# Performance work log

Hardware: AMD Instinct MI355X
Metric: run time of the kernel (lower is better)

The kernel has to match this reference:

```python
"""Hybrid bidirectional diffusion / flow-matching backbone over latent tokens with an un-noised context prefix.

Inputs:
  x      (BATCH, SEQ, D_MODEL)      noisy latent tokens, flattened grid: row = t // GRID_W, col = t % GRID_W
  c      (BATCH, D_MODEL)           per-sample conditioning (timestep + pooled condition)
  ctx    (BATCH, CTX_LEN, D_MODEL)  context tokens (no grid, no position)
  c_ctx  (D_MODEL,)                 learned conditioning vector used for the context tokens
  plus per-layer weights (stacked over even / odd layers).
Even layers: GQA (per-head q/k RMSNorm, 2-D axial rotary) and MLA (low-rank q and kv, decoupled
  2-D axial rotary key) as parallel head groups of one combined input projection.
Odd layers: bidirectional chunked GLA (low-rank forget gates, one scan per direction) and FNet-style
  2-D Fourier mixing of channel groups, as parallel groups of one combined input projection.
Every branch output is multiplied by a SiLU gate path, concatenated, and sent through one output projection.
Output: (BATCH, SEQ, D_MODEL) latent stream after the final RMSNorm.
"""
import jax
import jax.numpy as jnp
from jax import lax
import numpy as np

D_MODEL = 4096
BATCH = 2
SEQ = 8192
DEPTH = 2

GRID_W = 64
CTX_LEN = 256
ROPE_THETA = 10000.0
Q_BLOCK = 128
EPS = 1e-6

GQA_HEADS = 16
GQA_KV_HEADS = 4
GQA_HEAD_DIM = 128
MLA_HEADS = 16
MLA_Q_LORA = 1024
MLA_KV_LORA = 512
MLA_NOPE = 128
MLA_ROPE = 64
MLA_V = 128
ATT_MIX = GQA_HEADS * GQA_HEAD_DIM + MLA_HEADS * MLA_V
ATT_SIZES = [GQA_HEADS * GQA_HEAD_DIM, GQA_KV_HEADS * GQA_HEAD_DIM, GQA_KV_HEADS * GQA_HEAD_DIM,
             MLA_Q_LORA, MLA_KV_LORA, MLA_ROPE]
ATT_IN = sum(ATT_SIZES) + ATT_MIX

GLA_HEADS = 6
GLA_DK = 256
GLA_DV = 512
GLA_GATE_RANK = 16
GLA_GATE_TAU = 16.0
GLA_CHUNK = 64
FNET_GROUPS = 4
FNET_DIM = 256
REC_MIX = GLA_HEADS * GLA_DV + FNET_GROUPS * FNET_DIM
REC_SIZES = [GLA_HEADS * GLA_DK, GLA_HEADS * GLA_DK, GLA_HEADS * GLA_DV,
             GLA_GATE_RANK, GLA_GATE_RANK, FNET_GROUPS * FNET_DIM]
REC_IN = sum(REC_SIZES) + REC_MIX

N_EVEN = (DEPTH + 1) // 2
N_ODD = DEPTH // 2


F32 = jnp.float32


def rms_norm(x, g):
    xf = x.astype(F32)
    y = xf * lax.rsqrt(jnp.mean(xf * xf, axis=-1, keepdims=True) + EPS)
    return (y * g.astype(F32)).astype(x.dtype)


def split_cols(p, sizes):
    return jnp.split(p, [int(s) for s in np.cumsum(sizes)], axis=-1)


def axial_rope(n, rot_dim):
    rows = n // GRID_W
    row = jnp.repeat(jnp.arange(rows, dtype=F32), GRID_W)
    col = jnp.tile(jnp.arange(GRID_W, dtype=F32), rows)
    quarter = rot_dim // 4
    inv_freq = ROPE_THETA ** (-jnp.arange(quarter, dtype=F32) / quarter)
    ang = jnp.concatenate([row[:, None] * inv_freq, col[:, None] * inv_freq], axis=-1)
    return jnp.cos(ang), jnp.sin(ang)


def apply_rope(x, rope):
    if rope is None:
        return x
    cos, sin = rope
    cos = cos[None, :, None, :]
    sin = sin[None, :, None, :]
    x1, x2 = jnp.split(x.astype(F32), 2, axis=-1)
    return jnp.concatenate([x1 * cos - x2 * sin, x1 * sin + x2 * cos], axis=-1).astype(x.dtype)


def block_attention(q, k, v, scale):
    b, sq, hkv, grp, dh = q.shape
    nb = sq // Q_BLOCK
    qb = q.reshape(b, nb, Q_BLOCK, hkv, grp, dh).transpose(1, 0, 2, 3, 4, 5)

    def one_block(qblk):
        s = jnp.einsum('bqhgd,bkhd->bhgqk', qblk, k, preferred_element_type=F32) * scale
        p = jax.nn.softmax(s, axis=-1).astype(v.dtype)
        return jnp.einsum('bhgqk,bkhd->bqhgd', p, v)

    o = lax.map(one_block, qb)
    return o.transpose(1, 0, 2, 3, 4, 5).reshape(b, sq, hkv * grp * v.shape[-1])


def attn_prep(h, w_in, qn_g, kn_g, cq_g, ckv_g, w_uq, w_ukv, rope_a, rope_b):
    b, s, _ = h.shape
    qa, ka, va, cq, ckv, kr, gate = split_cols(h @ w_in, ATT_SIZES)
    qa = apply_rope(rms_norm(qa.reshape(b, s, GQA_HEADS, GQA_HEAD_DIM), qn_g), rope_a)
    ka = apply_rope(rms_norm(ka.reshape(b, s, GQA_KV_HEADS, GQA_HEAD_DIM), kn_g), rope_a)
    va = va.reshape(b, s, GQA_KV_HEADS, GQA_HEAD_DIM)
    qb = (rms_norm(cq, cq_g) @ w_uq).reshape(b, s, MLA_HEADS, MLA_NOPE + MLA_ROPE)
    qb = jnp.concatenate([qb[..., :MLA_NOPE], apply_rope(qb[..., MLA_NOPE:], rope_b)], axis=-1)
    kv = (rms_norm(ckv, ckv_g) @ w_ukv).reshape(b, s, MLA_HEADS, MLA_NOPE + MLA_V)
    kr = apply_rope(kr.reshape(b, s, 1, MLA_ROPE), rope_b)
    kb = jnp.concatenate([kv[..., :MLA_NOPE], jnp.broadcast_to(kr, (b, s, MLA_HEADS, MLA_ROPE))], axis=-1)
    vb = kv[..., MLA_NOPE:]
    return qa, ka, va, qb, kb, vb, gate


def attn_mixer(h_lat, h_ctx, w_in, qn_g, kn_g, cq_g, ckv_g, w_uq, w_ukv, w_out, need_ctx):
    n = h_lat.shape[1]
    rope_a = axial_rope(n, GQA_HEAD_DIM)
    rope_b = axial_rope(n, MLA_ROPE)
    qa, ka, va, qb, kb, vb, g = attn_prep(h_lat, w_in, qn_g, kn_g, cq_g, ckv_g, w_uq, w_ukv, rope_a, rope_b)
    qa_c, ka_c, va_c, qb_c, kb_c, vb_c, g_c = attn_prep(h_ctx, w_in, qn_g, kn_g, cq_g, ckv_g, w_uq, w_ukv, None, None)
    group = GQA_HEADS // GQA_KV_HEADS

    def mix(qa, qb, ka, va, kb, vb, g):
        b, s = qa.shape[:2]
        oa = block_attention(qa.reshape(b, s, GQA_KV_HEADS, group, GQA_HEAD_DIM), ka, va, GQA_HEAD_DIM ** -0.5)
        ob = block_attention(qb.reshape(b, s, MLA_HEADS, 1, MLA_NOPE + MLA_ROPE), kb, vb,
                             (MLA_NOPE + MLA_ROPE) ** -0.5)
        y = jnp.concatenate([oa, ob], axis=-1) * jax.nn.silu(g)
        return y @ w_out

    out_lat = mix(qa, qb,
                  jnp.concatenate([ka, ka_c], axis=1), jnp.concatenate([va, va_c], axis=1),
                  jnp.concatenate([kb, kb_c], axis=1), jnp.concatenate([vb, vb_c], axis=1), g)
    out_ctx = mix(qa_c, qb_c, ka_c, va_c, kb_c, vb_c, g_c) if need_ctx else None
    return out_lat, out_ctx


def rec_prep(h, w_in, wg_f, bg_f, wg_b, bg_b):
    b, s, _ = h.shape
    q, k, v, gdf, gdb, u, gate = split_cols(h @ w_in, REC_SIZES)
    q = q.reshape(b, s, GLA_HEADS, GLA_DK) * (GLA_DK ** -0.5)
    k = k.reshape(b, s, GLA_HEADS, GLA_DK)
    v = v.reshape(b, s, GLA_HEADS, GLA_DV)

    def log_gate(gd, w, bias):
        z = (gd @ w + bias).astype(F32)
        return (jax.nn.log_sigmoid(z) / GLA_GATE_TAU).reshape(b, s, GLA_HEADS, GLA_DK)

    lf = log_gate(gdf, wg_f, bg_f)
    lb = log_gate(gdb, wg_b, bg_b)
    u = u.reshape(b, s, FNET_GROUPS, FNET_DIM)
    return q, k, v, lf, lb, u, gate


def gla_scan(q, k, v, lg, s0):
    b, s, h, dk = q.shape
    dv = v.shape[-1]
    nc = s // GLA_CHUNK

    def chunks(t):
        return t.reshape(b, nc, GLA_CHUNK, h, t.shape[-1]).transpose(1, 0, 3, 2, 4)

    mask = jnp.tril(jnp.ones((GLA_CHUNK, GLA_CHUNK), dtype=bool))

    def step(state, inp):
        qc, kc, vc, gc = inp
        qf = qc.astype(F32)
        kf = kc.astype(F32)
        vf = vc.astype(F32)
        cum = jnp.cumsum(gc, axis=2)
        o_inter = jnp.einsum('bhcd,bhde->bhce', qf * jnp.exp(cum), state)
        decay = jnp.exp(jnp.where(mask[:, :, None], cum[:, :, :, None, :] - cum[:, :, None, :, :], -jnp.inf))
        att = jnp.einsum('bhid,bhjd,bhijd->bhij', qf, kf, decay)
        o_intra = jnp.einsum('bhij,bhje->bhie', att, vf)
        last = cum[:, :, -1, :]
        state = jnp.exp(last)[..., None] * state + jnp.einsum(
            'bhcd,bhce->bhde', kf * jnp.exp(last[:, :, None, :] - cum), vf)
        return state, o_inter + o_intra

    state, o = lax.scan(step, s0, (chunks(q), chunks(k), chunks(v), chunks(lg)))
    o = o.transpose(1, 0, 3, 2, 4).reshape(b, s, h, dv).astype(v.dtype)
    return o, state


def gla_bidir(q, k, v, lf, lb, sf0, sb0):
    of, sf = gla_scan(q, k, v, lf, sf0)
    ob, sb = gla_scan(jnp.flip(q, 1), jnp.flip(k, 1), jnp.flip(v, 1), jnp.flip(lb, 1), sb0)
    return of + jnp.flip(ob, 1), sf, sb


def fourier_mix(u):
    return jnp.fft.fft2(u.astype(F32), axes=(1, 3), norm='ortho').real.astype(u.dtype)


def rec_mixer(h_lat, h_ctx, w_in, wg_f, bg_f, wg_b, bg_b, on_g, w_out, need_ctx):
    q, k, v, lf, lb, u, g = rec_prep(h_lat, w_in, wg_f, bg_f, wg_b, bg_b)
    qc, kc, vc, lfc, lbc, uc, gc = rec_prep(h_ctx, w_in, wg_f, bg_f, wg_b, bg_b)
    zero = jnp.zeros((h_ctx.shape[0], GLA_HEADS, GLA_DK, GLA_DV), F32)
    o_ctx, s_f, s_b = gla_bidir(qc, kc, vc, lfc, lbc, zero, zero)
    o_lat, _, _ = gla_bidir(q, k, v, lf, lb, s_f, s_b)

    def finish(o, u, g):
        b, s = o.shape[:2]
        o = rms_norm(o, on_g).reshape(b, s, GLA_HEADS * GLA_DV)
        f = fourier_mix(u).reshape(b, s, FNET_GROUPS * FNET_DIM)
        return (jnp.concatenate([o, f], axis=-1) * jax.nn.silu(g)) @ w_out

    out_lat = finish(o_lat, u, g)
    out_ctx = finish(o_ctx, uc, gc) if need_ctx else None
    return out_lat, out_ctx


def setup_inputs(seed: int = 0) -> dict:
    key = jax.random.key(seed)
    ks = iter(jax.random.split(key, 32))
    D = D_MODEL

    def nrm(shape, std):
        return jax.random.normal(next(ks), shape, jnp.float32) * std

    def gain(shape):
        return 1.0 + nrm(shape, 0.02)

    return {
        'x': nrm((BATCH, SEQ, D), 1.0),
        'c': nrm((BATCH, D), 1.0),
        'ctx': nrm((BATCH, CTX_LEN, D), 1.0),
        'c_ctx': nrm((D,), 1.0),
        'norm_g': gain((DEPTH, D)),
        'ada_w': nrm((DEPTH, D, 3 * D), 0.5 * D ** -0.5),
        'ada_b': nrm((DEPTH, 3 * D), 0.02),
        'att_w_in': nrm((N_EVEN, D, ATT_IN), D ** -0.5),
        'att_qn_g': gain((N_EVEN, GQA_HEAD_DIM)),
        'att_kn_g': gain((N_EVEN, GQA_HEAD_DIM)),
        'mla_cq_g': gain((N_EVEN, MLA_Q_LORA)),
        'mla_ckv_g': gain((N_EVEN, MLA_KV_LORA)),
        'mla_w_uq': nrm((N_EVEN, MLA_Q_LORA, MLA_HEADS * (MLA_NOPE + MLA_ROPE)), MLA_Q_LORA ** -0.5),
        'mla_w_ukv': nrm((N_EVEN, MLA_KV_LORA, MLA_HEADS * (MLA_NOPE + MLA_V)), MLA_KV_LORA ** -0.5),
        'att_w_out': nrm((N_EVEN, ATT_MIX, D), ATT_MIX ** -0.5),
        'rec_w_in': nrm((N_ODD, D, REC_IN), D ** -0.5),
        'gla_wg_f': nrm((N_ODD, GLA_GATE_RANK, GLA_HEADS * GLA_DK), GLA_GATE_RANK ** -0.5),
        'gla_bg_f': nrm((N_ODD, GLA_HEADS * GLA_DK), 0.1),
        'gla_wg_b': nrm((N_ODD, GLA_GATE_RANK, GLA_HEADS * GLA_DK), GLA_GATE_RANK ** -0.5),
        'gla_bg_b': nrm((N_ODD, GLA_HEADS * GLA_DK), 0.1),
        'gla_on_g': gain((N_ODD, GLA_DV)),
        'rec_w_out': nrm((N_ODD, REC_MIX, D), REC_MIX ** -0.5),
        'final_g': gain((D,)),
    }


def reference(x, c, ctx, c_ctx, norm_g, ada_w, ada_b, att_w_in, att_qn_g, att_kn_g, mla_cq_g, mla_ckv_g,
              mla_w_uq, mla_w_ukv, att_w_out, rec_w_in, gla_wg_f, gla_bg_f, gla_wg_b, gla_bg_b, gla_on_g,
              rec_w_out, final_g):
    x_ctx = ctx
    for layer in range(DEPTH):
        need_ctx = layer < DEPTH - 1
        mod = jax.nn.silu(c) @ ada_w[layer] + ada_b[layer]
        shift, scale, gate = jnp.split(mod[:, None, :], 3, axis=-1)
        mod_c = jax.nn.silu(c_ctx) @ ada_w[layer] + ada_b[layer]
        shift_c, scale_c, gate_c = jnp.split(mod_c, 3, axis=-1)
        h = rms_norm(x, norm_g[layer]) * (1.0 + scale) + shift
        hc = rms_norm(x_ctx, norm_g[layer]) * (1.0 + scale_c) + shift_c
        i = layer // 2
        if layer % 2 == 0:
            y, yc = attn_mixer(h, hc, att_w_in[i], att_qn_g[i], att_kn_g[i], mla_cq_g[i], mla_ckv_g[i],
                               mla_w_uq[i], mla_w_ukv[i], att_w_out[i], need_ctx)
        else:
            y, yc = rec_mixer(h, hc, rec_w_in[i], gla_wg_f[i], gla_bg_f[i], gla_wg_b[i], gla_bg_b[i],
                              gla_on_g[i], rec_w_out[i], need_ctx)
        x = x + gate * y
        if need_ctx:
            x_ctx = x_ctx + gate_c * yc
    return rms_norm(x, final_g)
```

## Files before the change

kernel.hip:

```cpp
#define MODE 4
#include <hip/hip_runtime.h>
#include <cstdio>
#include <cstdint>
namespace fk {
#define LAS __attribute__((address_space(3)))
#define GAS __attribute__((address_space(1)))
typedef unsigned short bf16_t;
typedef short bf16x8 __attribute__((ext_vector_type(8)));
typedef short s16x4 __attribute__((ext_vector_type(4)));
typedef float f32x2 __attribute__((ext_vector_type(2)));
typedef float f32x4 __attribute__((ext_vector_type(4)));
typedef float f32x8 __attribute__((ext_vector_type(8)));
typedef float f32x16 __attribute__((ext_vector_type(16)));
typedef unsigned u32x2 __attribute__((ext_vector_type(2)));
typedef unsigned u32x4 __attribute__((ext_vector_type(4)));

constexpr int NWAVES = 8, NTHR = 512;
constexpr int D = 4096, NB = 2, S = 8192, CTX = 256, SB = S + CTX  , M = NB * SB  , NPANEL = M / 256  , PPB = SB / 256  ;
constexpr float EPS = 1e-6f;

__device__ __forceinline__ unsigned cvt_pk_bf16(float lo, float hi) { unsigned r; asm volatile("v_cvt_pk_bf16_f32 %0, %1, %2" : "=v"(r) : "v"(lo), "v"(hi)); return r; }
__device__ __forceinline__ float bf_lo(unsigned w) { return __uint_as_float(w << 16); }
__device__ __forceinline__ float bf_hi(unsigned w) { return __uint_as_float(w & 0xffff0000u); }
__device__ __forceinline__ float bf2f(bf16_t b) { return __uint_as_float(((unsigned)b) << 16); }
__device__ __forceinline__ float fast_silu(float x) { return x * __builtin_amdgcn_rcpf(1.f + __expf(-x)); }
__device__ __forceinline__ float wave_sum(float v) {
#pragma unroll
    for (int o = 1; o < 64; o <<= 1) v += __shfl_xor(v, o);
    return v;
}
#define LDS_WAIT() asm volatile("s_waitcnt lgkmcnt(0)" ::: "memory")
#define VM_WAIT() asm volatile("s_waitcnt vmcnt(0)" ::: "memory")

#define XB_TMO      128
#define XB_XCNT(j)  (256  + 64 * (j))
#define XB_XSUB(j)  (1280 + 64 * (j))
#define XB_XGEN(j)  (2304 + 64 * (j))
#define XB_TOP      3328
#define XB_TOPGEN   3392
#define XCD_BAR_WORDS 3456
#define XB_SPIN_CAP (1u << 24)
__device__ __forceinline__ unsigned xb_ld(unsigned* p)              { return __hip_atomic_load(p, __ATOMIC_RELAXED, __HIP_MEMORY_SCOPE_AGENT); }
__device__ __forceinline__ unsigned xb_add(unsigned* p, unsigned v) { return __hip_atomic_fetch_add(p, v, __ATOMIC_RELAXED, __HIP_MEMORY_SCOPE_AGENT); }
__device__ __forceinline__ unsigned xb_xcc_id() { return (unsigned)__builtin_amdgcn_s_getreg((3 << 11) | 20) & 0xFu; }
#define XB_SPIN(cond, bar) do { unsigned _sp = 0; while (cond) { __builtin_amdgcn_s_sleep(1); \
    if ((++_sp & 255u) == 0u) { if (xb_ld(&(bar)[XB_TMO])) break; if (_sp > XB_SPIN_CAP) { atomicAdd(&(bar)[XB_TMO], 1u); break; } } } } while (0)
struct XcdBarrier { unsigned* bar; unsigned x; volatile LAS unsigned* st; };
__device__ __forceinline__ XcdBarrier xcd_barrier_post(unsigned* bar, volatile LAS unsigned* st) {
    XcdBarrier b; b.bar = bar; b.x = xb_xcc_id(); b.st = st;
    if (threadIdx.x == 0) (void)xb_add(&bar[XB_XCNT(b.x)], 1u);
    return b;
}
__device__ __forceinline__ void xcd_barrier_complete(unsigned* bar, unsigned x, unsigned& nloc, unsigned& nx) {
    const unsigned G = gridDim.x * gridDim.y * gridDim.z;
    unsigned sum, cnt, mine, sp = 0u;
    for (;;) {
        sum = 0u; cnt = 0u; mine = 0u;
#pragma unroll
        for (unsigned j = 0; j < 16; ++j) { const unsigned c = xb_ld(&bar[XB_XCNT(j)]); sum += c; cnt += (c > 0u) ? 1u : 0u; mine = (j == x) ? c : mine; }
        if (sum == G) break;
        __builtin_amdgcn_s_sleep(1);
        if ((++sp & 255u) == 0u) { if (xb_ld(&bar[XB_TMO])) break; if (sp > XB_SPIN_CAP) { atomicAdd(&bar[XB_TMO], 1u); break; } }
    }
    nloc = mine > 0u ? mine : 1u; nx = cnt > 0u ? cnt : 1u;
}
__device__ __forceinline__ void xcd_barrier(const XcdBarrier& b) {
    asm volatile("s_waitcnt vmcnt(0)" ::: "memory");
    __syncthreads();
    if (threadIdx.x == 0) {
        unsigned* bar = b.bar;
        __builtin_amdgcn_s_waitcnt(0);
        unsigned nloc = b.st[0], nx = b.st[1];
        if (nloc == 0u) { xcd_barrier_complete(bar, b.x, nloc, nx); b.st[0] = nloc; b.st[1] = nx; }
        const unsigned old = xb_add(&bar[XB_XSUB(b.x)], 1u);
        const unsigned gen = old / nloc;
        if (old + 1u == (gen + 1u) * nloc) {
            __builtin_amdgcn_fence(__ATOMIC_RELEASE, "agent");
            asm volatile("s_waitcnt vmcnt(0)" ::: "memory");
            const unsigned og = xb_add(&bar[XB_TOP], 1u);
            const unsigned tg = og / nx;
            if (og + 1u == (tg + 1u) * nx) xb_add(&bar[XB_TOPGEN], 1u);
            else XB_SPIN(xb_ld(&bar[XB_TOPGEN]) == tg, bar);
            __builtin_amdgcn_fence(__ATOMIC_ACQUIRE, "agent");
            xb_add(&bar[XB_XGEN(b.x)], 1u);
            asm volatile("s_waitcnt vmcnt(0)" ::: "memory");
        } else {
            XB_SPIN(xb_ld(&bar[XB_XGEN(b.x)]) == gen, bar);
            __builtin_amdgcn_fence(__ATOMIC_ACQUIRE, "agent");
            asm volatile("s_waitcnt vmcnt(0)" ::: "memory");
        }
    }
    __syncthreads();
}

constexpr int BM = 256, BK = 64, HALF = 128, HTB = HALF * BK * 2, STAGE_BYTES = 8 * HTB, NXCD = 8, WGM = 8;
__host__ __device__ __forceinline__ int lds_byte(int r, int c) { const int st = (r >> 4) * 2 + (c >> 5), rr = r & 15, cc = c & 31, ob = rr * 64 + cc * 2; return st * 1024 + (ob ^ (((ob >> 9) & 1) << 5)); }
__host__ __device__ __forceinline__ void stage_rc(int b, int& R, int& C) { const int st = b / 1024, sb = b % 1024, swz = sb ^ (((sb >> 9) & 1) << 5); R = (st >> 1) * 16 + swz / 64; C = (st & 1) * 32 + (swz % 64) / 2; }
__host__ __device__ __forceinline__ int perm32(int rho) { const int n = rho >> 4, i = rho & 15; return 8 * (i >> 2) + 4 * n + (i & 3); }
struct Unit { int pm, pn, ko; };
struct Gemm { const bf16_t* A; const bf16_t* Bt; int K, lda, ldb; };
struct Order {
    int nM, nN, nwg, G, c, skip;
    __device__ void init(int nM_, int nN_, int G_, int c_, int skip_) { nM = nM_; nN = nN_; nwg = nM * nN; G = G_; c = c_; skip = skip_; }
    __device__ bool next(int i, Unit& u) const {
        const long L = (long)i * G + c; if (L >= nwg) return false;
        int wgid = (int)L; { const int q = nwg / NXCD, r = nwg % NXCD, xcd = wgid % NXCD, off = wgid / NXCD; wgid = (xcd < r ? xcd * (q + 1) : r * (q + 1) + (xcd - r) * q) + off; }
        const int nig = WGM * nN, gid = wgid / nig, fm = gid * WGM, gsz = (nM - fm) < WGM ? (nM - fm) : WGM;
        int pm = fm + ((wgid % nig) % gsz); if (skip && pm >= 32) pm += 1;
        u.pm = pm; u.pn = (wgid % nig) / gsz; u.ko = 0; return true;
    }
};
struct OrderKr {
    int bid;
    __device__ bool next(int i, Unit& u) const {
        int L; if (bid >= 196) { if (i >= 8) return false; L = (bid - 196) * 8 + i; } else { if (i >= 1 || bid >= 48) return false; L = 480 + bid; }
        u.pm = L >> 3; u.pn = 0; u.ko = (L & 7) * 512; return true;
    }
};
struct OrderL0t {
    Order base; int G, c;
    __device__ bool next(int i, Unit& u) const { const int L = i * G + c; if (L < 2244) return base.next(i, u); if (L < 2304) { u.pm = L - 2244; u.pn = 34; u.ko = 0; return true; } return false; }
};
struct OrderKr6 {
    int bid;
    __device__ bool next(int i, Unit& u) const { if (i >= 1 || bid >= 48) return false; u.pm = 60 + (bid >> 3); u.pn = 0; u.ko = (bid & 7) * 512; return true; }
};
struct OrderCtx {
    int bid;
    __device__ bool next(int i, Unit& u) const { if (i >= 1) return false; u.pm = 32 + 33 * (bid >> 7); u.pn = (bid >> 3) & 15; u.ko = (bid & 7) * 512; return true; }
};
template <class Epi, class Sched>
__device__ __forceinline__ void gemm_phase(LAS unsigned char* lds, const Gemm g, const Sched& S, const Epi& E) {
    const int tid = threadIdx.x, wid = __builtin_amdgcn_readfirstlane(tid >> 6), lane = tid & 63, wr = wid >> 2, wc = wid & 3, fr = lane & 15, fq = lane >> 4;
    const int K = g.K, nt = K / BK;
    unsigned voffA[2], voffB[2];
#pragma unroll
    for (int i = 0; i < 2; ++i) { int R, C; stage_rc(tid * 16 + i * 8192, R, C); const int Rb = Epi::PERM ? ((R & ~31) + perm32(R & 31)) : R;
        voffA[i] = (unsigned)(R * g.lda + C) * 2u; voffB[i] = (unsigned)(Rb * g.ldb + C) * 2u; }
    const size_t kstep = (size_t)(BK * 2);
    const size_t hstepA = (size_t)HALF * g.lda * 2, hstepB = (size_t)HALF * g.ldb * 2;
    const size_t tstepA = 2 * hstepA, tstepB = 2 * hstepB;
    const unsigned ldsw = (unsigned)wid * 1024u;
    const int aoff = lds_byte(wr * 64 + fr, fq * 8), boff = lds_byte(wc * 32 + fr, fq * 8);
#define PG8_SA(b, h) (((b) * 2 + (h)) * HTB)
#define PG8_SB(b, h) ((4 + (b) * 2 + (h)) * HTB)
#define PG8_STAGE(bufoff, gbase, voff) do { _Pragma("unroll") for (int _i = 0; _i < 2; ++_i) \
        __builtin_amdgcn_global_load_lds((const unsigned*)((const char*)(gbase) + (voff)[_i]), (LAS unsigned*)(lds + (bufoff) + ldsw + _i * 8192), 16, 0, 0); } while (0)
#define PG8_LDA(dst, b, h) do { _Pragma("unroll") for (int m = 0; m < 4; ++m) _Pragma("unroll") for (int k = 0; k < 2; ++k) dst[m][k] = *(const LAS bf16x8*)(lds + PG8_SA(b, h) + aoff + m * 2048 + k * 1024); } while (0)
#define PG8_LDB(dst, b, h) do { _Pragma("unroll") for (int n = 0; n < 2; ++n) _Pragma("unroll") for (int k = 0; k < 2; ++k) dst[n][k] = *(const LAS bf16x8*)(lds + PG8_SB(b, h) + boff + n * 2048 + k * 1024); } while (0)
#define PG8_MMA(ai, bj, At, Bt) do { __builtin_amdgcn_s_setprio(1); _Pragma("unroll") for (int m = 0; m < 4; ++m) _Pragma("unroll") for (int n = 0; n < 2; ++n) _Pragma("unroll") for (int k = 0; k < 2; ++k) \
        acc[ai][bj][m][n] = __builtin_amdgcn_mfma_f32_16x16x32_bf16(Bt[n][k], At[m][k], acc[ai][bj][m][n], 0, 0, 0); __builtin_amdgcn_s_setprio(0); } while (0)
#define PG8_WAIT_V(n) asm volatile("s_waitcnt vmcnt(" #n ")" ::: "memory")
#define PG8_WAIT_L(n) asm volatile("s_waitcnt lgkmcnt(" #n ")" ::: "memory")
#define PG8_BAR __builtin_amdgcn_s_barrier()
#define PG8_SCHED __builtin_amdgcn_sched_barrier(0)
    Unit cur, nxt; int ui = 0;
    if (!S.next(0, cur)) return;
    f32x4 acc[2][2][4][2];
#pragma unroll
    for (int a = 0; a < 2; ++a)
#pragma unroll
        for (int b = 0; b < 2; ++b)
#pragma unroll
            for (int m = 0; m < 4; ++m)
#pragma unroll
                for (int n = 0; n < 2; ++n) acc[a][b][m][n] = (f32x4){0.f, 0.f, 0.f, 0.f};
    bf16x8 At[4][2], B0[2][2], B1[2][2];
    const char* cA = (const char*)g.A + (size_t)cur.pm * tstepA + (size_t)cur.ko * 2; const char* cB = (const char*)g.Bt + (size_t)cur.pn * tstepB + (size_t)cur.ko * 2;
    PG8_STAGE(PG8_SB(0, 0), cB, voffB); PG8_STAGE(PG8_SB(0, 1), cB + hstepB, voffB); PG8_STAGE(PG8_SA(0, 0), cA, voffA); PG8_STAGE(PG8_SA(0, 1), cA + hstepA, voffA);
    if (wr == 1) PG8_BAR;
    PG8_WAIT_V(2); PG8_BAR;
    PG8_STAGE(PG8_SB(1, 0), cB + kstep, voffB); PG8_STAGE(PG8_SA(1, 0), cA + kstep, voffA); PG8_STAGE(PG8_SB(1, 1), cB + hstepB + kstep, voffB);
    PG8_WAIT_V(6); PG8_BAR;
    for (;;) {
        const bool has_next = S.next(ui + 1, nxt);
        const char* nA = has_next ? (const char*)g.A + (size_t)nxt.pm * tstepA + (size_t)nxt.ko * 2 : cA; const char* nB = has_next ? (const char*)g.Bt + (size_t)nxt.pn * tstepB + (size_t)nxt.ko * 2 : cB;
        for (int t = 0; t < nt; t += 2) {
            const bool last = (t == nt - 2);
            const char* a1 = cA + (size_t)(t + 1) * kstep;
            const char* a2 = last ? nA : cA + (size_t)(t + 2) * kstep; const char* b2 = last ? nB : cB + (size_t)(t + 2) * kstep;
            const char* a3 = a2 + kstep; const char* b3 = b2 + kstep;
            PG8_LDB(B0, 0, 0); PG8_LDB(B1, 0, 1); PG8_SCHED; PG8_LDA(At, 0, 0); PG8_STAGE(PG8_SA(1, 1), a1 + hstepA, voffA);
            PG8_WAIT_V(8); PG8_WAIT_L(0); PG8_BAR; PG8_MMA(0, 0, At, B0); PG8_MMA(0, 1, At, B1); PG8_BAR; PG8_SCHED;
            PG8_LDA(At, 0, 1); PG8_STAGE(PG8_SB(0, 0), b2, voffB); PG8_STAGE(PG8_SB(0, 1), b2 + hstepB, voffB); PG8_STAGE(PG8_SA(0, 0), a2, voffA);
            PG8_WAIT_V(8); PG8_WAIT_L(0); PG8_BAR; PG8_MMA(1, 0, At, B0); PG8_MMA(1, 1, At, B1); PG8_BAR; PG8_SCHED;
            PG8_LDB(B0, 1, 0); PG8_LDB(B1, 1, 1); PG8_SCHED; PG8_LDA(At, 1, 0); PG8_STAGE(PG8_SA(0, 1), a2 + hstepA, voffA);
            PG8_WAIT_V(8); PG8_WAIT_L(0); PG8_BAR; PG8_MMA(0, 0, At, B0); PG8_MMA(0, 1, At, B1); PG8_BAR; PG8_SCHED;
            PG8_LDA(At, 1, 1); PG8_STAGE(PG8_SB(1, 0), b3, voffB); PG8_STAGE(PG8_SB(1, 1), b3 + hstepB, voffB); PG8_STAGE(PG8_SA(1, 0), a3, voffA);
            PG8_WAIT_V(8); PG8_WAIT_L(0); PG8_BAR; PG8_MMA(1, 0, At, B0); PG8_MMA(1, 1, At, B1); PG8_BAR; PG8_SCHED;
        }
        if (wr == 0) PG8_BAR;
        E(acc, cur, wr, wc, fr, fq);
        if (!has_next) break;
#pragma unroll
        for (int a = 0; a < 2; ++a)
#pragma unroll
            for (int b = 0; b < 2; ++b)
#pragma unroll
                for (int m = 0; m < 4; ++m)
#pragma unroll
                    for (int n = 0; n < 2; ++n) acc[a][b][m][n] = (f32x4){0.f, 0.f, 0.f, 0.f};
        cur = nxt; cA = nA; cB = nB; ++ui;
        if (wr == 1) PG8_BAR;
    }
    PG8_WAIT_V(0);
    PG8_BAR;
#undef PG8_SA
#undef PG8_SB
#undef PG8_STAGE
#undef PG8_LDA
#undef PG8_LDB
#undef PG8_MMA
#undef PG8_WAIT_V
#undef PG8_WAIT_L
#undef PG8_BAR
#undef PG8_SCHED
}
}
namespace fk {
constexpr size_t MiB = 1u << 20;
constexpr size_t WS_CTL = 0;
constexpr size_t WS_MOD = 1 * MiB;
constexpr size_t WS_ROPEA = 2 * MiB;
constexpr size_t WS_ROPEB = 2 * MiB + 64 * 1024;
constexpr size_t WS_CS = 2 * MiB + 128 * 1024;
constexpr size_t WS_SSQ = 3 * MiB;
constexpr size_t WS_KR = 4 * MiB;
constexpr size_t WS_GD = 7 * MiB;
constexpr size_t WS_GAM = 1391 * MiB;
constexpr size_t WS_AT = 14 * MiB;
constexpr size_t WS_W1T = 40 * MiB;
constexpr size_t WS_WUQ = 110 * MiB;
constexpr size_t WS_WUKV = 116 * MiB;
constexpr size_t WS_WO = 120 * MiB;
constexpr size_t WS_W4T = 152 * MiB;
constexpr size_t WS_WO2 = 242 * MiB;
constexpr size_t WS_DM = 274 * MiB;
constexpr size_t WS_H = 402 * MiB;
constexpr size_t WS_L = 534 * MiB;
constexpr size_t WS_A1 = WS_L;
constexpr size_t WS_CQKV = WS_L + 99 * MiB;
constexpr size_t WS_G0 = WS_L + 149 * MiB;
constexpr size_t WS_QB = WS_L + 281 * MiB;
constexpr size_t WS_KVB = WS_L + 380 * MiB;
constexpr size_t WS_Y0 = WS_L + 512 * MiB;
constexpr size_t WS_QK1 = WS_L;
constexpr size_t WS_V1 = WS_L + 99 * MiB;
constexpr size_t WS_U1 = WS_L + 198 * MiB;
constexpr size_t WS_G1 = WS_L + 231 * MiB;
constexpr size_t WS_QT = WS_L + 363 * MiB;
constexpr size_t WS_KT = WS_L + 462 * MiB;
constexpr size_t WS_VT = WS_L + 561 * MiB;
constexpr size_t WS_AB = WS_L + 660 * MiB;
constexpr size_t WS_VTF = WS_L + 726 * MiB;
constexpr size_t WS_O00 = WS_QK1, WS_O01 = WS_V1;
constexpr size_t WS_O10 = WS_L + 758 * MiB, WS_O11 = WS_H;
constexpr size_t WS_BF = 1398 * MiB;
constexpr size_t WS_PCS = WS_VTF;
constexpr size_t WS_F4096 = WS_SSQ;
constexpr size_t WS_Y1 = WS_QT;
constexpr size_t WS_LEND = WS_L + 758 * MiB;
constexpr size_t WS_PART = WS_L + 660 * MiB;
constexpr size_t WS_X1C = 1448 * MiB;
constexpr size_t WS_TOTAL = 1456 * MiB;
static_assert(WS_O10 + 99 * MiB <= WS_GAM && WS_GAM + 7 * MiB <= WS_BF && WS_BF + 34 * MiB <= WS_X1C && WS_QT + 132 * MiB <= WS_VT, "ws map");
constexpr int CW_BAR = 4096;

constexpr int LDS_STAGE = 0;
constexpr int LDS_X = 151552;
constexpr int LDS_MISC = 159744;
constexpr int LDS_BYTES = 160256;

struct Args { const float* in[23]; float* out; unsigned char* ws; int ph_lo, ph_hi, var, pad; };

struct Frame { LAS unsigned char* lds; int tid, lane, wave, G, bid; };

__device__ __forceinline__ int map_w1(int n) {
    if (n < 2560) { const int h = n >> 7, p = n & 127; return h * 128 + (p >> 1) + 64 * (p & 1); }
    if (n < 4608) return n;
    if (n < 8704) return 4672 + (n - 4608);
    if (n < 8768) { const int p = n - 8704; return 4608 + (p >> 1) + 32 * (p & 1); }
    return -1;
}
__device__ __forceinline__ int map_uq(int n) { const int h = n / 192, w = n % 192; if (w < 128) return n; const int p = w - 128; return h * 192 + 128 + (p >> 1) + 32 * (p & 1); }
__device__ __forceinline__ int map_w4(int n) {
    if (n < 6144) return n;
    if (n < 7168) return 6176 + (n - 6144);
    if (n < 11264) return 7200 + (n - 7168);
    if (n < 11296) return 6144 + (n - 11264);
    return -1;
}
__device__ __forceinline__ void tr_item(const float* W, int K, int Nsrc, bf16_t* WT, LAS float* scr, int k0, int n0, int lane, int srccol, const float* kscale, float cscale) {
#pragma unroll
    for (int i = 0; i < 32; ++i) { const int kk = 2 * i + (lane >> 5); float v = srccol >= 0 ? W[(size_t)(k0 + kk) * Nsrc + srccol] : 0.f;
        v *= kscale ? cscale * kscale[k0 + kk] : cscale; scr[kk * 33 + (lane & 31)] = v; }
    LDS_WAIT(); asm volatile("" ::: "memory");
    const int c = lane & 7;
#pragma unroll
    for (int j = 0; j < 4; ++j) { const int n = (lane >> 3) + 8 * j; const LAS float* s = scr + (8 * c) * 33 + n;
        u32x4 o; o.x = cvt_pk_bf16(s[0 * 33], s[1 * 33]); o.y = cvt_pk_bf16(s[2 * 33], s[3 * 33]); o.z = cvt_pk_bf16(s[4 * 33], s[5 * 33]); o.w = cvt_pk_bf16(s[6 * 33], s[7 * 33]);
        *(u32x4*)(WT + (size_t)(n0 + n) * K + k0 + 8 * c) = o; }
    LDS_WAIT(); asm volatile("" ::: "memory");
}
__device__ __forceinline__ void mod_gemv(const Frame& F, const Args& a, int l0, int nl, int wg0, int nwg) {
    if (F.bid < wg0) return;
    LAS float* sc = (LAS float*)(F.lds + 72 * 1024);
    LAS float* red = (LAS float*)(F.lds + 120 * 1024);
    __syncthreads();
    for (int i = F.tid; i < 3 * D; i += NTHR) { const float v = i < 2 * D ? a.in[1][i] : a.in[3][i - 2 * D]; sc[i] = v / (1.f + expf(-v)); }
    __syncthreads();
    float* mod = (float*)(a.ws + WS_MOD);
    const int rsub = F.lane >> 3, c4 = (F.lane & 7) * 4;
    for (int u = F.bid - wg0; u < 384 * nl; u += nwg) {
        const int l = l0 + u / 384, n0 = (u % 384) * 32;
        const float* W = a.in[5] + (size_t)l * D * 12288 + n0 + c4;
        f32x4 a0 = {0.f, 0.f, 0.f, 0.f}, a1 = a0, a2 = a0;
        const int kb = F.wave * 512 + rsub;
#pragma unroll 8
        for (int k = kb; k < kb + 512; k += 8) { const f32x4 w = *(const f32x4*)(W + (size_t)k * 12288); a0 += w * sc[k]; a1 += w * sc[D + k]; a2 += w * sc[2 * D + k]; }
#pragma unroll
        for (int o = 8; o < 64; o <<= 1) {
#pragma unroll
            for (int i = 0; i < 4; ++i) { a0[i] += __shfl_xor(a0[i], o); a1[i] += __shfl_xor(a1[i], o); a2[i] += __shfl_xor(a2[i], o); } }
        if (F.lane < 8) { *(LAS f32x4*)(red + (F.wave * 3 + 0) * 32 + c4) = a0; *(LAS f32x4*)(red + (F.wave * 3 + 1) * 32 + c4) = a1; *(LAS f32x4*)(red + (F.wave * 3 + 2) * 32 + c4) = a2; }
        __syncthreads();
        if (F.tid < 96) { const int r = F.tid >> 5, cl = F.tid & 31; float sm = 0.f;
#pragma unroll
            for (int w = 0; w < 8; ++w) sm += red[(w * 3 + r) * 32 + cl];
            mod[(l * 3 + r) * 12288 + n0 + cl] = sm + a.in[6][l * 12288 + n0 + cl]; }
        __syncthreads();
    }
}
__device__ __forceinline__ void p0_prologue(const Frame& F, const Args& a) {
    unsigned char* ws = a.ws;
    mod_gemv(F, a, 0, 2, 0, F.G);
    __syncthreads();
    {
        LAS float* scr = (LAS float*)(F.lds + F.wave * 8448);
        const int gw = F.bid * NWAVES + F.wave, NGW = F.G * NWAVES;
        constexpr int I0 = 64 * 280, I1 = 16 * 96, I2 = 8 * 128;
        constexpr int NIT = I0 + I1 + I2;
        for (int it = gw; it < NIT; it += NGW) {
            int r = it; const int cl = F.lane & 31;
            if (r < I0) { const int nb = r % 280, kb = r / 280; tr_item(a.in[7], 4096, 8768, (bf16_t*)(ws + WS_W1T), scr, kb * 64, nb * 32, F.lane, map_w1(nb * 32 + cl), nullptr, 1.f); continue; } r -= I0;
            if (r < I1) { const int nb = r % 96, kb = r / 96; tr_item(a.in[12], 1024, 3072, (bf16_t*)(ws + WS_WUQ), scr, kb * 64, nb * 32, F.lane, map_uq(nb * 32 + cl), a.in[10], 1.f); continue; } r -= I1;
            { const int nb = r % 128, kb = r / 128; tr_item(a.in[13], 512, 4096, (bf16_t*)(ws + WS_WUKV), scr, kb * 64, nb * 32, F.lane, nb * 32 + cl, a.in[11], 1.f); }
        }
    }
    {
        const int gt = F.bid * NTHR + F.tid, NGT = F.G * NTHR;
        f32x2* ra = (f32x2*)(ws + WS_ROPEA); f32x2* rb = (f32x2*)(ws + WS_ROPEB); bf16_t* cs = (bf16_t*)(ws + WS_CS);
        for (int i = gt; i < 128 * 32; i += NGT) { const int pos = i >> 5, fi = i & 31; const float ang = (float)pos * powf(10000.f, -(float)fi / 32.f); ra[i] = (f32x2){cosf(ang), sinf(ang)}; }
        for (int i = gt; i < 128 * 16; i += NGT) { const int pos = i >> 4, fi = i & 15; const float ang = (float)pos * powf(10000.f, -(float)fi / 16.f); rb[i] = (f32x2){cosf(ang), sinf(ang)}; }
        for (int i = gt; i < 512 * 256; i += NGT) { const int m = i >> 8, c = i & 255, l = m & 255; const float x = (float)((l * c) & 255) * (2.f / 256.f);
            const float v = (m < 256) ? cospif(x) : sinpif(x); cs[i] = (bf16_t)(cvt_pk_bf16(v, 0.f) & 0xffffu); }
    }
}
__device__ __forceinline__ void late_convert(const Frame& F, const Args& a, int w0, int nw, int which) {
    const int gw = F.bid * NWAVES + F.wave - w0; if (gw < 0) return;
    LAS float* scr = (LAS float*)(F.lds + F.wave * 8448);
    constexpr int I3 = 64 * 128, I4 = 64 * 360;
    if (which == 0) { for (int it = gw; it < I3; it += nw) { const int nb = it % 128, kb = it / 128; tr_item(a.in[14], 4096, 4096, (bf16_t*)(a.ws + WS_WO), scr, kb * 64, nb * 32, F.lane, nb * 32 + (F.lane & 31), nullptr, 1.f); } }
    else { for (int it = gw; it < I4; it += nw) { const int nb = it % 360, kb = it / 360; tr_item(a.in[15], 4096, 11296, (bf16_t*)(a.ws + WS_W4T), scr, kb * 64, nb * 32, F.lane, map_w4(nb * 32 + (F.lane & 31)), nullptr, nb * 32 < 1536 ? 0.0625f : 1.f); } }
}
__device__ __forceinline__ void wo2_convert(const Frame& F, const Args& a, int w0, int nw) {
    __syncthreads();
    LAS float* scr = (LAS float*)(F.lds + F.wave * 8448);
    const int gw = F.bid * NWAVES + F.wave - w0;
    for (int it = gw; it < 64 * 128; it += nw) { const int nb = it % 128, kb = it / 128; tr_item(a.in[21], 4096, 4096, (bf16_t*)(a.ws + WS_WO2), scr, kb * 64, nb * 32, F.lane, nb * 32 + (F.lane & 31), nullptr, 1.f); }
}
constexpr int FKP = 4224;
__device__ __forceinline__ void dm_gen(const Frame& F, bf16_t* dm, int w0, int nw) {
    for (int r = w0; r < 8192; r += nw) { const int half = r >> 12, k = r & 4095;
        for (int q = F.tid; q < FKP / 8; q += NTHR) { float v[8];
#pragma unroll
            for (int j = 0; j < 8; ++j) { const int kk = q * 8 + j; const float x = (float)((k * kk) & 8191) * (1.f / 8192.f);
                v[j] = half == 0 ? (kk <= 4096 ? __builtin_amdgcn_cosf(x) : 0.f) : ((kk >= 1 && kk <= 4095) ? __builtin_amdgcn_sinf(x) : 0.f); }
            u32x4 o; o.x = cvt_pk_bf16(v[0], v[1]); o.y = cvt_pk_bf16(v[2], v[3]); o.z = cvt_pk_bf16(v[4], v[5]); o.w = cvt_pk_bf16(v[6], v[7]);
            *(u32x4*)(dm + (size_t)r * FKP + q * 8) = o; }
    }
}
__device__ __forceinline__ void hnorm_phase(const Frame& F, const float* xlat, const float* xctx, const float* g, const float* modl, bf16_t* H) {
    LAS f32x4* MA = (LAS f32x4*)F.lds;
    __syncthreads();
    for (int i = F.tid; i < 3 * 1024; i += NTHR) { const int r = i >> 10, n4 = i & 1023;
        const f32x4 gg = *((const f32x4*)g + n4), scl = *((const f32x4*)(modl + (size_t)r * 12288 + D) + n4), sh = *((const f32x4*)(modl + (size_t)r * 12288) + n4);
        MA[(r * 2 + 0) * 1024 + n4] = gg * (scl + 1.f); MA[(r * 2 + 1) * 1024 + n4] = sh; }
    __syncthreads();
    const int base = F.bid * (M / 256);
    for (int i0 = F.wave; i0 < M / 256; i0 += 16) {
        const int rot = (F.bid * 5) % (M / 256);
        const bool hasB = (i0 + 8) < M / 256;
        const int mA = base + (i0 + rot) % (M / 256), mB = base + (i0 + 8 + rot) % (M / 256);
        const int bA = mA / SB, rA = mA % SB, bB = hasB ? mB / SB : bA, rB = hasB ? mB % SB : rA;
        const float* srcA = rA < S ? xlat + ((size_t)bA * S + rA) * D : xctx + ((size_t)bA * CTX + (rA - S)) * D;
        const float* srcB = rB < S ? xlat + ((size_t)bB * S + rB) * D : xctx + ((size_t)bB * CTX + (rB - S)) * D;
        const LAS f32x4* mA_ = MA + (rA < S ? bA : 2) * 2048 + F.lane; const LAS f32x4* mB_ = MA + (rB < S ? bB : 2) * 2048 + F.lane;
        const f32x4* xa = (const f32x4*)srcA + F.lane; const f32x4* xb = (const f32x4*)srcB + F.lane;
        f32x4 va[16], vb[16]; float sa = 0.f, sb = 0.f;
#pragma unroll
        for (int j = 0; j < 16; ++j) va[j] = __builtin_nontemporal_load(xa + 64 * j);
#pragma unroll
        for (int j = 0; j < 16; ++j) vb[j] = __builtin_nontemporal_load(xb + 64 * j);
#pragma unroll
        for (int j = 0; j < 16; ++j) sa += (va[j].x * va[j].x + va[j].y * va[j].y) + (va[j].z * va[j].z + va[j].w * va[j].w);
#pragma unroll
        for (int j = 0; j < 16; ++j) sb += (vb[j].x * vb[j].x + vb[j].y * vb[j].y) + (vb[j].z * vb[j].z + vb[j].w * vb[j].w);
        const float rsa = 1.0f / sqrtf(wave_sum(sa) * (1.f / D) + EPS), rsb = 1.0f / sqrtf(wave_sum(sb) * (1.f / D) + EPS);
        u32x2* oa = (u32x2*)(H + (size_t)mA * D) + F.lane; u32x2* ob = (u32x2*)(H + (size_t)(hasB ? mB : mA) * D) + F.lane;
#pragma unroll
        for (int j = 0; j < 16; ++j) {
            { const f32x4 h = va[j] * rsa * mA_[64 * j] + mA_[1024 + 64 * j]; u32x2 w; w.x = cvt_pk_bf16(h.x, h.y); w.y = cvt_pk_bf16(h.z, h.w); oa[64 * j] = w; }
            if (hasB) { const f32x4 h = vb[j] * rsb * mB_[64 * j] + mB_[1024 + 64 * j]; u32x2 w; w.x = cvt_pk_bf16(h.x, h.y); w.y = cvt_pk_bf16(h.z, h.w); ob[64 * j] = w; } }
    }
    __syncthreads();
}
__device__ __forceinline__ u32x4 pack8(const f32x4 a, const f32x4 b) { u32x4 w; w.x = cvt_pk_bf16(a[0], a[1]); w.y = cvt_pk_bf16(a[2], a[3]); w.z = cvt_pk_bf16(b[0], b[1]); w.w = cvt_pk_bf16(b[2], b[3]); return w; }
__device__ __forceinline__ f32x4 rope2(const f32x4 v, const f32x4 cs) {
    return (f32x4){v[0] * cs[0] - v[1] * cs[1], v[0] * cs[1] + v[1] * cs[0], v[2] * cs[2] - v[3] * cs[3], v[2] * cs[3] + v[3] * cs[2]};
}
struct EpiL0 {
    static constexpr bool PERM = true;
    bf16_t* A1; bf16_t* CQKV; bf16_t* G0; bf16_t* KRb; float* SSQ; const float* qn_g; const float* kn_g; const float* ropeA; const float* ropeB; LAS float* X;
    __device__ __forceinline__ void operator()(const f32x4 (&acc)[2][2][4][2], const Unit& u, int wr, int wc, int fr, int fq) const {
        const int pn = u.pn, pb = u.pm % PPB; const bool lat = pb < 32;
        const int rowl0 = wr * 64 + fr; const size_t row0 = (size_t)u.pm * 256 + rowl0; const int cl = wc * 32 + 8 * fq;
        if (pn < 10) {
            const float* g = pn < 8 ? qn_g : kn_g; f32x4 gv[2];
#pragma unroll
            for (int n = 0; n < 2; ++n)
#pragma unroll
                for (int i = 0; i < 4; ++i) { const int p = cl + 4 * n + i; gv[n][i] = g[(p >> 1) + 64 * (p & 1)]; }
#pragma unroll
            for (int ai = 0; ai < 2; ++ai)
#pragma unroll
                for (int m = 0; m < 4; ++m)
#pragma unroll
                    for (int bj = 0; bj < 2; ++bj) { const f32x4 x0 = acc[ai][bj][m][0], x1 = acc[ai][bj][m][1];
                        float s = (x0[0] * x0[0] + x0[1] * x0[1]) + (x0[2] * x0[2] + x0[3] * x0[3]) + (x1[0] * x1[0] + x1[1] * x1[1]) + (x1[2] * x1[2] + x1[3] * x1[3]);
                        s += __shfl_xor(s, 16); s += __shfl_xor(s, 32);
                        if (fq == 0) X[((ai * 128 + rowl0 + 16 * m) * 2 + bj) * 4 + wc] = s; }
            LDS_WAIT(); __builtin_amdgcn_s_barrier(); asm volatile("" ::: "memory");
#pragma unroll
            for (int ai = 0; ai < 2; ++ai)
#pragma unroll
                for (int m = 0; m < 4; ++m) { const int rowl = ai * 128 + rowl0 + 16 * m; const int grow = 4 * pb + 2 * ai + wr, gcol = 16 * m + fr;
                    const int pos = wc < 2 ? grow : gcol;
#pragma unroll
                    for (int bj = 0; bj < 2; ++bj) { const f32x4 p4 = *(const LAS f32x4*)&X[(rowl * 2 + bj) * 4];
                        const float rs = 1.0f / sqrtf(((p4[0] + p4[1]) + (p4[2] + p4[3])) * (1.f / 128.f) + EPS);
                        f32x4 v0 = acc[ai][bj][m][0] * rs * gv[0], v1 = acc[ai][bj][m][1] * rs * gv[1];
                        if (lat) { const int fi = (16 * wc + 4 * fq) & 31; const f32x4 c0 = *(const f32x4*)(ropeA + (pos * 32 + fi) * 2), c1 = *(const f32x4*)(ropeA + (pos * 32 + fi + 2) * 2);
                            v0 = rope2(v0, c0); v1 = rope2(v1, c1); }
                        *(u32x4*)(A1 + (row0 + ai * 128 + 16 * m) * 3072 + pn * 256 + bj * 128 + cl) = pack8(v0, v1); } }
        } else if (pn < 12) {
#pragma unroll
            for (int ai = 0; ai < 2; ++ai)
#pragma unroll
                for (int m = 0; m < 4; ++m)
#pragma unroll
                    for (int bj = 0; bj < 2; ++bj) *(u32x4*)(A1 + (row0 + ai * 128 + 16 * m) * 3072 + pn * 256 + bj * 128 + cl) = pack8(acc[ai][bj][m][0], acc[ai][bj][m][1]);
        } else if (pn < 18) {
#pragma unroll
            for (int ai = 0; ai < 2; ++ai)
#pragma unroll
                for (int m = 0; m < 4; ++m) { float s = 0.f;
#pragma unroll
                    for (int bj = 0; bj < 2; ++bj) { const f32x4 x0 = acc[ai][bj][m][0], x1 = acc[ai][bj][m][1];
                        s += (x0[0] * x0[0] + x0[1] * x0[1]) + (x0[2] * x0[2] + x0[3] * x0[3]) + (x1[0] * x1[0] + x1[1] * x1[1]) + (x1[2] * x1[2] + x1[3] * x1[3]);
                        *(u32x4*)(CQKV + (row0 + ai * 128 + 16 * m) * 1536 + (pn - 12) * 256 + bj * 128 + cl) = pack8(x0, x1); }
                    s += __shfl_xor(s, 16); s += __shfl_xor(s, 32);
                    if (fq == 0) X[(ai * 128 + rowl0 + 16 * m) * 4 + wc] = s; }
            LDS_WAIT(); __builtin_amdgcn_s_barrier(); asm volatile("" ::: "memory");
            if (wc == 0 && fq == 0) {
#pragma unroll
                for (int ai = 0; ai < 2; ++ai)
#pragma unroll
                    for (int m = 0; m < 4; ++m) { const f32x4 p4 = *(const LAS f32x4*)&X[(ai * 128 + rowl0 + 16 * m) * 4];
                        SSQ[(row0 + ai * 128 + 16 * m) * 8 + (pn - 12)] = (p4[0] + p4[1]) + (p4[2] + p4[3]); } }
        } else if (pn < 34) {
#pragma unroll
            for (int ai = 0; ai < 2; ++ai)
#pragma unroll
                for (int m = 0; m < 4; ++m)
#pragma unroll
                    for (int bj = 0; bj < 2; ++bj) { f32x4 x0 = acc[ai][bj][m][0], x1 = acc[ai][bj][m][1];
#pragma unroll
                        for (int i = 0; i < 4; ++i) { x0[i] = fast_silu(x0[i]); x1[i] = fast_silu(x1[i]); }
                        *(u32x4*)(G0 + (row0 + ai * 128 + 16 * m) * 4096 + (pn - 18) * 256 + bj * 128 + cl) = pack8(x0, x1); }
        } else {
            if (wc < 2) {
#pragma unroll
                for (int ai = 0; ai < 2; ++ai)
#pragma unroll
                    for (int m = 0; m < 4; ++m) { const int grow = 4 * pb + 2 * ai + wr, gcol = 16 * m + fr; const int pos = wc < 1 ? grow : gcol;
                        f32x4 v0 = acc[ai][0][m][0], v1 = acc[ai][0][m][1];
                        if (lat) { const int fi = (4 * fq) & 15; const f32x4 c0 = *(const f32x4*)(ropeB + (pos * 16 + fi) * 2), c1 = *(const f32x4*)(ropeB + (pos * 16 + fi + 2) * 2);
                            v0 = rope2(v0, c0); v1 = rope2(v1, c1); }
                        *(u32x4*)(KRb + (row0 + ai * 128 + 16 * m) * 64 + cl) = pack8(v0, v1); } }
        }
    }
};
template <int UPM> struct EpiUp {
    static constexpr bool PERM = true;
    bf16_t* O; int ld; const float* SSQ; const float* ropeB;
    __device__ __forceinline__ void operator()(const f32x4 (&acc)[2][2][4][2], const Unit& u, int wr, int wc, int fr, int fq) const {
        const int pb = u.pm % PPB; const bool lat = pb < 32;
        const int rowl0 = wr * 64 + fr; const size_t row0 = (size_t)u.pm * 256 + rowl0;
#pragma unroll
        for (int ai = 0; ai < 2; ++ai)
#pragma unroll
            for (int m = 0; m < 4; ++m) { const size_t row = row0 + ai * 128 + 16 * m; float rs;
                if (UPM == 0) { const f32x4 p4 = *(const f32x4*)(SSQ + row * 8); rs = 1.0f / sqrtf(((p4[0] + p4[1]) + (p4[2] + p4[3])) * (1.f / 1024.f) + EPS); }
                else { const f32x2 p2 = *(const f32x2*)(SSQ + row * 8 + 4); rs = 1.0f / sqrtf((p2[0] + p2[1]) * (1.f / 512.f) + EPS); }
                const int grow = 4 * pb + 2 * ai + wr, gcol = 16 * m + fr;
#pragma unroll
                for (int bj = 0; bj < 2; ++bj) { const int c0 = u.pn * 256 + bj * 128 + wc * 32 + 8 * fq;
                    f32x4 v0 = acc[ai][bj][m][0] * rs, v1 = acc[ai][bj][m][1] * rs;
                    if (UPM == 0) { const int w = c0 % 192;
                        if (lat && w >= 128) { const int p = w - 128; const int pos = p < 32 ? grow : gcol; const int fi = (p >> 1) & 15;
                            const f32x4 c0v = *(const f32x4*)(ropeB + (pos * 16 + fi) * 2), c1v = *(const f32x4*)(ropeB + (pos * 16 + fi + 2) * 2);
                            v0 = rope2(v0, c0v); v1 = rope2(v1, c1v); } }
                    *(u32x4*)(O + row * ld + c0) = pack8(v0, v1); } }
    }
};
struct EpiPartKr {
    static constexpr bool PERM = true;
    float* P;
    __device__ __forceinline__ void operator()(const f32x4 (&acc)[2][2][4][2], const Unit& u, int wr, int wc, int fr, int fq) const {
        if (wc >= 2) return;
        float* base = P + ((size_t)(u.ko >> 9) * M + (size_t)u.pm * 256 + wr * 64 + fr) * 64 + wc * 32 + 8 * fq;
#pragma unroll
        for (int ai = 0; ai < 2; ++ai)
#pragma unroll
            for (int m = 0; m < 4; ++m) { float* p = base + (size_t)(ai * 128 + 16 * m) * 64; *(f32x4*)p = acc[ai][0][m][0]; *(f32x4*)(p + 4) = acc[ai][0][m][1]; }
    }
};
struct EpiPartCtx {
    static constexpr bool PERM = false;
    float* P;
    __device__ __forceinline__ void operator()(const f32x4 (&acc)[2][2][4][2], const Unit& u, int wr, int wc, int fr, int fq) const {
        float* base = P + ((size_t)(u.ko >> 9) * 512 + (size_t)(u.pm / PPB) * 256 + wr * 64 + fr) * D + u.pn * 256 + wc * 32 + 4 * fq;
#pragma unroll
        for (int ai = 0; ai < 2; ++ai)
#pragma unroll
            for (int m = 0; m < 4; ++m)
#pragma unroll
                for (int bj = 0; bj < 2; ++bj)
#pragma unroll
                    for (int n = 0; n < 2; ++n) *(f32x4*)(base + (size_t)(ai * 128 + 16 * m) * D + bj * 128 + n * 16) = acc[ai][bj][m][n];
    }
};
__device__ __forceinline__ void kr_finalize(const Frame& F, const float* P, const float* ropeB, bf16_t* KRb, int m0, int nrows) {
    for (int it = F.bid * NTHR + F.tid; it < nrows * 8; it += F.G * NTHR) {
        const int m = m0 + (it >> 3), c8 = it & 7; f32x4 v0 = {0.f, 0.f, 0.f, 0.f}, v1 = v0;
#pragma unroll
        for (int ks = 0; ks < 8; ++ks) { const float* p = P + ((size_t)ks * M + m) * 64 + c8 * 8; v0 += *(const f32x4*)p; v1 += *(const f32x4*)(p + 4); }
        const int r = m % SB;
        if (r < S) { const int pos = c8 < 4 ? (r >> 6) : (r & 63), fi = (4 * c8) & 15;
            v0 = rope2(v0, *(const f32x4*)(ropeB + (pos * 16 + fi) * 2)); v1 = rope2(v1, *(const f32x4*)(ropeB + (pos * 16 + fi + 2) * 2)); }
        *(u32x4*)(KRb + (size_t)m * 64 + c8 * 8) = pack8(v0, v1);
    }
}
struct EpiRes {
    static constexpr bool PERM = false;
    const float* xlat; const float* xctx; const float* modl; float* olat; float* octx;
    __device__ __forceinline__ void operator()(const f32x4 (&acc)[2][2][4][2], const Unit& u, int wr, int wc, int fr, int fq) const {
        const int b = u.pm / PPB, pb = u.pm % PPB; const bool lat = pb < 32;
        const size_t r0 = lat ? ((size_t)b * S + 256 * pb) : ((size_t)b * CTX);
        const float* src = (lat ? xlat : xctx) + r0 * D; float* dst = (lat ? olat : octx) + r0 * D;
        const float* gt = modl + (size_t)(lat ? b : 2) * 12288 + 2 * D;
        const int rowl0 = wr * 64 + fr, col0 = u.pn * 256 + wc * 32 + 4 * fq;
        f32x4 gv[2][2];
#pragma unroll
        for (int bj = 0; bj < 2; ++bj)
#pragma unroll
            for (int n = 0; n < 2; ++n) gv[bj][n] = *(const f32x4*)(gt + col0 + bj * 128 + n * 16);
#pragma unroll
        for (int ai = 0; ai < 2; ++ai)
#pragma unroll
            for (int m = 0; m < 4; ++m) { const size_t off = (size_t)(ai * 128 + rowl0 + 16 * m) * D + col0;
#pragma unroll
                for (int bj = 0; bj < 2; ++bj)
#pragma unroll
                    for (int n = 0; n < 2; ++n) { const f32x4 xs = *(const f32x4*)(src + off + bj * 128 + n * 16);
                        *(f32x4*)(dst + off + bj * 128 + n * 16) = xs + gv[bj][n] * acc[ai][bj][m][n]; }
                if (m & 1) asm volatile("" ::: "memory"); }
    }
};

namespace att {
using bf16 = unsigned short;
constexpr int   D = 128, NW = 8, QBLK = 32, KVBLK = 64;
constexpr float THR = 8.f;
constexpr size_t SHM_V = KVBLK * D * 2;
#define KSWZ(row, colB) ((row) * 256 + ((colB) ^ (((row) & 7) << 4)))
#define SBAR() __builtin_amdgcn_sched_barrier(0)
__device__ __forceinline__ int crow(int r, int hi) { return (r & 3) + 8 * (r >> 2) + 4 * hi; }
__device__ __forceinline__ unsigned cvtpk(float lo, float hi) {
  unsigned r; asm volatile("v_cvt_pk_bf16_f32 %0, %1, %2" : "=v"(r) : "v"(lo), "v"(hi)); return r;
}
template <typename TIn> struct Stage;
template <> struct Stage<bf16>  { using T = bf16x8;
  __device__ static __forceinline__ T ld8(const bf16* p) { return *reinterpret_cast<const bf16x8*>(p); }
  __device__ static __forceinline__ bf16x8 tobf(T x) { return x; } };
template <> struct Stage<float> { using T = f32x8;
  __device__ static __forceinline__ T ld8(const float* p) { return *reinterpret_cast<const f32x8*>(p); }
  __device__ static __forceinline__ bf16x8 tobf(T x) {
    u32x4 w = {cvtpk(x[0], x[1]), cvtpk(x[2], x[3]), cvtpk(x[4], x[5]), cvtpk(x[6], x[7])}; return *reinterpret_cast<bf16x8*>(&w); } };

template <int DQK> __device__ __forceinline__ void partialSM(f32x16& p0, f32x16& p1, float& m_reg, float& mn, float& alpha) {
  constexpr float SCALE = DQK == 128 ? 0.088388347648318440f : 0.072168783648703220f;
  constexpr float C = SCALE * 1.4426950408889634f;
  float pmax = p0[0]; for (int r = 1; r < 16; ++r) pmax = fmaxf(pmax, p0[r]); for (int r = 0; r < 16; ++r) pmax = fmaxf(pmax, p1[r]);
  { auto rr = __builtin_amdgcn_permlane32_swap(__float_as_uint(pmax), __float_as_uint(pmax), false, false);
    pmax = fmaxf(__uint_as_float(rr[0]), __uint_as_float(rr[1])); }
  if (__builtin_expect(__all(pmax - m_reg <= THR / SCALE), 1)) { mn = m_reg; alpha = 1.f; }
  else { mn = fmaxf(m_reg, pmax); alpha = __builtin_amdgcn_exp2f((m_reg - mn) * C); m_reg = mn; }
  float mnC = -mn * C;
  for (int r = 0; r < 16; ++r) p0[r] = fmaf(p0[r], C, mnC); for (int r = 0; r < 16; ++r) p1[r] = fmaf(p1[r], C, mnC);
  for (int r = 0; r < 16; ++r) p0[r] = __builtin_amdgcn_exp2f(p0[r]);
}
__device__ __forceinline__ void finishSM(f32x16& p0, f32x16& p1, float alpha, float& l_reg, bf16x8& pa0, bf16x8& pa1, bf16x8& pa2, bf16x8& pa3) {
  for (int r = 0; r < 16; ++r) p1[r] = __builtin_amdgcn_exp2f(p1[r]);
  float ps = 0; for (int r = 0; r < 16; ++r) ps += p0[r]; for (int r = 0; r < 16; ++r) ps += p1[r];
  { auto rr = __builtin_amdgcn_permlane32_swap(__float_as_uint(ps), __float_as_uint(ps), false, false);
    ps = __uint_as_float(rr[0]) + __uint_as_float(rr[1]); }
  l_reg = l_reg * alpha + ps;
#define PK4(P, BASE, OUT) do { unsigned a0 = cvtpk(P[BASE + 0], P[BASE + 1]), a1 = cvtpk(P[BASE + 2], P[BASE + 3]);   \
    unsigned b0 = cvtpk(P[BASE + 4], P[BASE + 5]), b1 = cvtpk(P[BASE + 6], P[BASE + 7]);                              \
    auto r0 = __builtin_amdgcn_permlane32_swap(a0, b0, false, false); auto r1 = __builtin_amdgcn_permlane32_swap(a1, b1, false, false); \
    u32x4 w = {r0[0], r1[0], r0[1], r1[1]}; OUT = *reinterpret_cast<bf16x8*>(&w); } while (0)
  PK4(p0, 0, pa0); PK4(p0, 8, pa1); PK4(p1, 0, pa2); PK4(p1, 8, pa3);
#undef PK4
}
#define KSWZP(row, colB, KP) ((row) * (KP) + ((colB) ^ (((row) & 7) << 4)))
template <int DQK, int NQR> __device__ __forceinline__ void qkt(f32x16& p0, f32x16& p1, const bf16* Ks, const bf16x8* qr, int r32, int hi, const char* qx) {
  p0 = f32x16{}; p1 = f32x16{};
  for (int d0 = NQR; d0 < DQK / 16; ++d0) { int cb = (d0 * 16 + hi * 8) * 2;
    bf16x8 qv = *reinterpret_cast<const bf16x8*>(qx + (d0 - NQR) * 1024);
    bf16x8 b0 = *reinterpret_cast<const bf16x8*>((const char*)Ks + KSWZP(r32, cb, DQK * 2));
    bf16x8 b1 = *reinterpret_cast<const bf16x8*>((const char*)Ks + KSWZP(32 + r32, cb, DQK * 2));
    p0 = __builtin_amdgcn_mfma_f32_32x32x16_bf16(b0, qv, p0, 0, 0, 0);
    p1 = __builtin_amdgcn_mfma_f32_32x32x16_bf16(b1, qv, p1, 0, 0, 0); }
  for (int d0 = 0; d0 < NQR; ++d0) { int cb = (d0 * 16 + hi * 8) * 2;
    bf16x8 b0 = *reinterpret_cast<const bf16x8*>((const char*)Ks + KSWZP(r32, cb, DQK * 2));
    bf16x8 b1 = *reinterpret_cast<const bf16x8*>((const char*)Ks + KSWZP(32 + r32, cb, DQK * 2));
    p0 = __builtin_amdgcn_mfma_f32_32x32x16_bf16(b0, qr[d0], p0, 0, 0, 0);
    p1 = __builtin_amdgcn_mfma_f32_32x32x16_bf16(b1, qr[d0], p1, 0, 0, 0); }
}
__device__ __forceinline__ int v_st(int k, int c) { const int kk = (k & ~0xC) | ((k & 4) << 1) | ((k & 8) >> 1); return ((kk >> 3) * 4 + (c >> 5)) * 512 + ((kk & 7) * 32 + (c & 31)) * 2; }
__device__ __forceinline__ int v_rd_base(int lane) { return ((lane & 3) << 3) | (((lane >> 2) & 3) << 6) | (((lane >> 4) & 1) << 5) | (((lane >> 5) & 1) << 8); }
constexpr int v_rd_off(int d0, int ks, int half) { return d0 * 512 + ks * 4096 + half * 2048; }
template <int OFF> __device__ __forceinline__ s16x4 tr_read(int vb) {
  s16x4 r; asm volatile("ds_read_b64_tr_b16 %0, %1 offset:%2" : "=&v"(r) : "v"(vb), "i"(OFF) : "memory"); return r;
}
template <int D0> __device__ __forceinline__ void pv_one(f32x16& od, int vb, bf16x8 pa0, bf16x8 pa1, bf16x8 pa2, bf16x8 pa3) {
  const s16x4 l0 = tr_read<v_rd_off(D0, 0, 0)>(vb), h0 = tr_read<v_rd_off(D0, 0, 1)>(vb), l1 = tr_read<v_rd_off(D0, 1, 0)>(vb), h1 = tr_read<v_rd_off(D0, 1, 1)>(vb);
  const s16x4 l2 = tr_read<v_rd_off(D0, 2, 0)>(vb), h2 = tr_read<v_rd_off(D0, 2, 1)>(vb), l3 = tr_read<v_rd_off(D0, 3, 0)>(vb), h3 = tr_read<v_rd_off(D0, 3, 1)>(vb);
  asm volatile("s_waitcnt lgkmcnt(0)" ::: "memory"); SBAR();
#define PK(L, H) (bf16x8){L[0], L[1], L[2], L[3], H[0], H[1], H[2], H[3]}
  od = __builtin_amdgcn_mfma_f32_32x32x16_bf16(pa0, PK(l0, h0), od, 0, 0, 0);
  od = __builtin_amdgcn_mfma_f32_32x32x16_bf16(pa1, PK(l1, h1), od, 0, 0, 0);
  od = __builtin_amdgcn_mfma_f32_32x32x16_bf16(pa2, PK(l2, h2), od, 0, 0, 0);
  od = __builtin_amdgcn_mfma_f32_32x32x16_bf16(pa3, PK(l3, h3), od, 0, 0, 0);
#undef PK
}
__device__ __forceinline__ void pv_d0(f32x16* o, int vb, bf16x8 pa0, bf16x8 pa1, bf16x8 pa2, bf16x8 pa3) {
  pv_one<0>(o[0], vb, pa0, pa1, pa2, pa3); pv_one<1>(o[1], vb, pa0, pa1, pa2, pa3); pv_one<2>(o[2], vb, pa0, pa1, pa2, pa3); pv_one<3>(o[3], vb, pa0, pa1, pa2, pa3);
}

template <typename TQ, int LDQ, int LDK, int LDO, int DQK, int LDK2, int SDEPTH, int NQR>
__device__ __forceinline__ void attn_dense_body(const TQ* __restrict__ Qb, const bf16* __restrict__ Kh, const bf16* __restrict__ K2h, const bf16* __restrict__ Vh,
                                                bf16* __restrict__ Ob, const bf16* __restrict__ Gb, int seq, char* lds) {
  constexpr size_t SHM_K = 64 * DQK * 2; constexpr bool X = DQK == 192;
  using St = Stage<bf16>; using SQ = Stage<TQ>;
  int tid_o = threadIdx.x; asm volatile("" : "+v"(tid_o));
  const int tid = tid_o, wid = __builtin_amdgcn_readfirstlane(tid >> 6), lane = tid & 63, r32 = lane & 31, hi = lane >> 5;
  bf16* V_lds = (bf16*)lds; bf16* K_lds = (bf16*)(lds + 2 * SHM_V);
  float* ws = (float*)(lds + 2 * SHM_V + 2 * SHM_K) + wid * 64; float* li_l = ws; float* al_l = ws + 32;
  float m_reg = -1e30f, l_reg = 0; f32x16 o[4] = {}; bf16x8 qr[NQR]; char* qx = lds + 2 * SHM_V + 2 * SHM_K + 2048 + wid * ((DQK / 16 - NQR) * 1024) + lane * 16;
  const TQ* Qw = Qb + (long)(wid * QBLK + r32) * LDQ + hi * 8;
#pragma unroll
  for (int d0 = 0; d0 < NQR; ++d0) qr[d0] = SQ::tobf(SQ::ld8(Qw + d0 * 16));
#pragma unroll
  for (int d0 = NQR; d0 < DQK / 16; ++d0) *reinterpret_cast<bf16x8*>(qx + (d0 - NQR) * 1024) = SQ::tobf(SQ::ld8(Qw + d0 * 16));
  const int sr = tid >> 4, sc = (tid & 15) * 8, vst0 = v_st(sr, sc), vst1 = v_st(32 + sr, sc);
  const int vb0 = (int)(uintptr_t)V_lds + v_rd_base(lane);
  const int sr2 = tid >> 3, sc2 = (tid & 7) * 8;
  struct { typename St::T vs0, vs1, ks0, ks1, ks2; } sr_[SDEPTH];
  const unsigned voff = (unsigned)(sr * LDK + sc) * 2u, k2off = (unsigned)(sr2 * LDK2 + sc2) * 2u;
#define SLOAD(i, k0) do { const char* vb_ = (const char*)Vh + (size_t)(k0) * (LDK * 2); const char* kb_ = (const char*)Kh + (size_t)(k0) * (LDK * 2); \
    sr_[i].vs0 = *(const bf16x8*)(vb_ + voff); sr_[i].vs1 = *(const bf16x8*)(vb_ + 32 * LDK * 2 + voff); \
    sr_[i].ks0 = *(const bf16x8*)(kb_ + voff); sr_[i].ks1 = *(const bf16x8*)(kb_ + 32 * LDK * 2 + voff); \
    if constexpr (X) sr_[i].ks2 = *(const bf16x8*)((const char*)K2h + (size_t)(k0) * (LDK2 * 2) + k2off); } while (0)
#define SWRITE(b, i) do { *(bf16x8*)((char*)V_lds + (b) * SHM_V + vst0) = St::tobf(sr_[i].vs0);          \
    *(bf16x8*)((char*)V_lds + (b) * SHM_V + vst1) = St::tobf(sr_[i].vs1); int kc = sc * 2;               \
    *(bf16x8*)((char*)K_lds + (b) * SHM_K + KSWZP(sr, kc, DQK * 2)) = St::tobf(sr_[i].ks0);                       \
    *(bf16x8*)((char*)K_lds + (b) * SHM_K + KSWZP(32 + sr, kc, DQK * 2)) = St::tobf(sr_[i].ks1); \
    if constexpr (X) *(bf16x8*)((char*)K_lds + (b) * SHM_K + KSWZP(sr2, 256 + sc2 * 2, DQK * 2)) = St::tobf(sr_[i].ks2); } while (0)
#define SWAIT() do { if constexpr (SDEPTH == 2) { if constexpr (X) asm volatile("s_waitcnt vmcnt(5)" ::: "memory"); else asm volatile("s_waitcnt vmcnt(4)" ::: "memory"); } else asm volatile("s_waitcnt vmcnt(0)" ::: "memory"); } while (0)
#define RESC(a) do { if (__any((a) < 1.f)) { if (hi == 0) al_l[r32] = (a); asm volatile("s_waitcnt lgkmcnt(0)" ::: "memory"); \
    for (int d = 0; d < 4; ++d) for (int r = 0; r < 16; ++r) o[d][r] *= al_l[crow(r, hi)]; } } while (0)
  f32x16 pA0, pA1, pB0, pB1; float mnA, mnB, alA, alB; bf16x8 pa0, pa1, pa2, pa3; const int NT = seq / KVBLK;
  constexpr int SE = 0, SO = SDEPTH - 1;
  SLOAD(SE, 0); asm volatile("s_waitcnt vmcnt(0)" ::: "memory"); SWRITE(0, SE); __syncthreads();
  qkt<DQK, NQR>(pA0, pA1, K_lds, qr, r32, hi, qx); partialSM<DQK>(pA0, pA1, m_reg, mnA, alA);
  SLOAD(SO, KVBLK); if constexpr (SDEPTH == 2) { if (2 < NT) SLOAD(SE, 2 * KVBLK); }
  SWAIT(); SWRITE(1, SO); __syncthreads();
  for (int j = 1; j + 1 < NT; j += 2) {
    SBAR(); qkt<DQK, NQR>(pB0, pB1, (bf16*)((char*)K_lds + SHM_K), qr, r32, hi, qx);
    finishSM(pA0, pA1, alA, l_reg, pa0, pa1, pa2, pa3); SBAR();
    SLOAD(SO, (j + SDEPTH) * KVBLK); SBAR();
    pv_d0(o, vb0, pa0, pa1, pa2, pa3); partialSM<DQK>(pB0, pB1, m_reg, mnB, alB);
    __syncthreads(); SWAIT(); SWRITE(0, SE);
    RESC(alB); __syncthreads();
    SBAR(); qkt<DQK, NQR>(pA0, pA1, K_lds, qr, r32, hi, qx);
    finishSM(pB0, pB1, alB, l_reg, pa0, pa1, pa2, pa3); SBAR();
    if (SDEPTH == 1 || j + 3 < NT) SLOAD(SE, (j + 1 + SDEPTH) * KVBLK); SBAR();
    pv_d0(o, vb0 + (int)SHM_V, pa0, pa1, pa2, pa3); partialSM<DQK>(pA0, pA1, m_reg, mnA, alA);
    __syncthreads(); SWAIT(); SWRITE(1, SO);
    RESC(alA); __syncthreads();
  }
  SBAR(); qkt<DQK, NQR>(pB0, pB1, (bf16*)((char*)K_lds + SHM_K), qr, r32, hi, qx);
  finishSM(pA0, pA1, alA, l_reg, pa0, pa1, pa2, pa3); SBAR();
  pv_d0(o, vb0, pa0, pa1, pa2, pa3); partialSM<DQK>(pB0, pB1, m_reg, mnB, alB);
  __syncthreads(); RESC(alB);
  finishSM(pB0, pB1, alB, l_reg, pa0, pa1, pa2, pa3); SBAR();
  pv_d0(o, vb0 + (int)SHM_V, pa0, pa1, pa2, pa3);
  if (hi == 0) li_l[r32] = l_reg; asm volatile("s_waitcnt lgkmcnt(0)" ::: "memory");
  float rli[16];
#pragma unroll
  for (int r = 0; r < 16; ++r) rli[r] = __builtin_amdgcn_rcpf(li_l[crow(r, hi)]);
  __syncthreads();
  {
    char* ep = lds + wid * 8704;
    int lane_e = hi * 4 * 272 + r32 * 2; asm volatile("" : "+v"(lane_e));
#pragma unroll
    for (int r = 0; r < 16; ++r) { const int ro = ((r & 3) + 8 * (r >> 2)) * 272;
#pragma unroll
      for (int d0 = 0; d0 < 4; ++d0) *(unsigned short*)(ep + lane_e + ro + d0 * 64) = (unsigned short)(cvtpk(o[d0][r] * rli[r], 0.f) & 0xffffu); }
    asm volatile("s_waitcnt lgkmcnt(0)" ::: "memory");
    int lane_q = lane; asm volatile("" : "+v"(lane_q));
    const int row0 = lane_q >> 4, ch = lane_q & 15;
    unsigned short* Yw = Ob + (long)(wid * QBLK + row0) * LDO + ch * 8; const unsigned short* Gw = Gb + (long)(wid * QBLK + row0) * LDO + ch * 8;
#pragma unroll
    for (int hf = 0; hf < 2; ++hf) { u32x4 gv[4], ov[4];
#pragma unroll
      for (int i = 0; i < 4; ++i) gv[i] = *(const u32x4*)(Gw + (long)(4 * (4 * hf + i)) * LDO);
#pragma unroll
      for (int i = 0; i < 4; ++i) ov[i] = *(const u32x4*)(ep + (row0 + 4 * (4 * hf + i)) * 272 + ch * 16);
#pragma unroll
      for (int i = 0; i < 4; ++i) { u32x4 w;
#pragma unroll
        for (int j = 0; j < 4; ++j) { const float lo = __uint_as_float(ov[i][j] << 16) * __uint_as_float(gv[i][j] << 16), hi2 = __uint_as_float(ov[i][j] & 0xffff0000u) * __uint_as_float(gv[i][j] & 0xffff0000u); w[j] = cvtpk(lo, hi2); }
        *(u32x4*)(Yw + (long)(4 * (4 * hf + i)) * LDO) = w; }
      asm volatile("" ::: "memory"); }
  }
  __syncthreads();
#undef SLOAD
#undef SWRITE
#undef SWAIT
#undef RESC
}

}

#ifndef ATT_NQR_A
#define ATT_NQR_A 6
#endif
#ifndef ATT_NQR_B
#define ATT_NQR_B 10
#endif
#ifndef ATT_SD_A
#define ATT_SD_A 2
#endif
#ifndef ATT_SD_B
#define ATT_SD_B 1
#endif
__device__ __forceinline__ void attn_phase(const Frame& F, const Args& a, unsigned char* lds_generic) {
    unsigned char* ws = a.ws;
    const bf16_t* A1 = (const bf16_t*)(ws + WS_A1); const bf16_t* QB = (const bf16_t*)(ws + WS_QB); const bf16_t* KVB = (const bf16_t*)(ws + WS_KVB);
    const bf16_t* KRb = (const bf16_t*)(ws + WS_KR); const bf16_t* G0 = (const bf16_t*)(ws + WS_G0); bf16_t* Y0 = (bf16_t*)(ws + WS_Y0);
    char* lds = (char*)lds_generic;
    const int x = F.bid & 7, slot = F.bid >> 3;
    for (int ii = 0; ii < ((a.var & 1) ? 0 : 5); ++ii) {
        int b, hd, q0, kb, seq;
        if (ii < 4) { const int i = (ii & 1) + 4 * (ii >> 1); const int p = i * 8 + x; b = p >> 5; hd = p & 31; q0 = b * SB + slot * 256; kb = b * SB; seq = SB; }
        else { if (F.bid >= 32) break; b = F.bid >> 4; hd = F.bid & 15; q0 = b * SB + S; kb = q0; seq = CTX; }
        att::attn_dense_body<att::bf16, 3072, 3072, 4096, 128, 64, ATT_SD_A, ATT_NQR_A>(A1 + (size_t)q0 * 3072 + hd * 128, A1 + (size_t)kb * 3072 + 2048 + (hd >> 2) * 128, nullptr,
                            A1 + (size_t)kb * 3072 + 2560 + (hd >> 2) * 128, Y0 + (size_t)q0 * 4096 + hd * 128, G0 + (size_t)q0 * 4096 + hd * 128, seq, lds);
        __syncthreads();
    }
    for (int ii = 0; ii < ((a.var & 2) ? 0 : 5); ++ii) {
        int b, h, q0, kb, seq;
        if (ii < 4) { const int i = 2 + (ii & 1) + 4 * (ii >> 1); const int p = i * 8 + x; b = p >> 5; h = (p & 31) - 16; q0 = b * SB + slot * 256; kb = b * SB; seq = SB; }
        else { if (F.bid >= 32) break; b = F.bid >> 4; h = F.bid & 15; q0 = b * SB + S; kb = q0; seq = CTX; }
        att::attn_dense_body<att::bf16, 3072, 4096, 4096, 192, 64, ATT_SD_B, ATT_NQR_B>(QB + (size_t)q0 * 3072 + h * 192, KVB + (size_t)kb * 4096 + h * 256, KRb + (size_t)kb * 64,
                            KVB + (size_t)kb * 4096 + h * 256 + 128, Y0 + (size_t)q0 * 4096 + 2048 + h * 128, G0 + (size_t)q0 * 4096 + 2048 + h * 128, seq, lds);
        __syncthreads();
    }
}
}
namespace fk {
constexpr int NCH = SB / 64;
constexpr int NC2_ = SB / 32;
struct EpiL1 {
    static constexpr bool PERM = true;
    bf16_t* QK1; bf16_t* VT; bf16_t* U1; bf16_t* G1; float* GD; int skip; LAS unsigned char* vx;
    __device__ __forceinline__ void operator()(const f32x4 (&acc)[2][2][4][2], const Unit& u, int wr, int wc, int fr, int fq) const {
        if (skip) return;
        const int pn = u.pn; const int rowl0 = wr * 64 + fr; const size_t row0 = (size_t)u.pm * 256 + rowl0; const int cl = wc * 32 + 8 * fq;
        if (pn >= 12 && pn < 24) {
            const int b = u.pm / PPB, pb = u.pm % PPB; const int cv = (pn - 12) * 256, h = cv >> 9; const int lane = fq * 16 + fr;
            LAS bf16_t* w = (LAS bf16_t*)(vx + (wr * 4 + wc) * 2048);
#pragma unroll
            for (int ai = 0; ai < 2; ++ai)
#pragma unroll
                for (int bj = 0; bj < 2; ++bj)
#pragma unroll
                    for (int mh = 0; mh < 2; ++mh) {
#pragma unroll
                        for (int mm = 0; mm < 2; ++mm) { const int m = 2 * mh + mm; const f32x4 x0 = acc[ai][bj][m][0], x1 = acc[ai][bj][m][1]; const int tl = 16 * mm + fr;
#pragma unroll
                            for (int j = 0; j < 4; ++j) { w[(8 * fq + j) * 32 + tl] = (bf16_t)(cvt_pk_bf16(x0[j], 0.f) & 0xffffu); w[(8 * fq + 4 + j) * 32 + tl] = (bf16_t)(cvt_pk_bf16(x1[j], 0.f) & 0xffffu); } }
                        LDS_WAIT(); asm volatile("" ::: "memory");
                        const int c32 = pb * 8 + 4 * ai + 2 * wr + mh; const int e0 = (cv & 511) + bj * 128 + wc * 32;
                        bf16_t* dst = VT + ((size_t)((b * 6 + h) * NC2_ + c32) * 512 + e0) * 32;
#pragma unroll
                        for (int i = 0; i < 2; ++i) { const int q = lane + 64 * i, el = q >> 2, tc = q & 3; *(u32x4*)(dst + el * 32 + tc * 8) = *(const LAS u32x4*)(w + el * 32 + tc * 8); }
                        LDS_WAIT(); asm volatile("" ::: "memory");
                    }
        } else if (pn < 28) {
            bf16_t* base; int ld, c0;
            if (pn < 12) { base = QK1; ld = 3072; c0 = pn * 256; } else { base = U1; ld = 1024; c0 = (pn - 24) * 256; }
#pragma unroll
            for (int ai = 0; ai < 2; ++ai)
#pragma unroll
                for (int m = 0; m < 4; ++m)
#pragma unroll
                    for (int bj = 0; bj < 2; ++bj) *(u32x4*)(base + (row0 + ai * 128 + 16 * m) * ld + c0 + bj * 128 + cl) = pack8(acc[ai][bj][m][0], acc[ai][bj][m][1]);
        } else if (pn < 44) {
#pragma unroll
            for (int ai = 0; ai < 2; ++ai)
#pragma unroll
                for (int m = 0; m < 4; ++m)
#pragma unroll
                    for (int bj = 0; bj < 2; ++bj) { f32x4 x0 = acc[ai][bj][m][0], x1 = acc[ai][bj][m][1];
#pragma unroll
                        for (int i = 0; i < 4; ++i) { x0[i] = fast_silu(x0[i]); x1[i] = fast_silu(x1[i]); }
                        *(u32x4*)(G1 + (row0 + ai * 128 + 16 * m) * 4096 + (pn - 28) * 256 + bj * 128 + cl) = pack8(x0, x1); }
        } else {
            if (wc == 0) {
#pragma unroll
                for (int ai = 0; ai < 2; ++ai)
#pragma unroll
                    for (int m = 0; m < 4; ++m) { float* g = GD + (row0 + ai * 128 + 16 * m) * 32 + 8 * fq; *(f32x4*)g = acc[ai][0][m][0]; *(f32x4*)(g + 4) = acc[ai][0][m][1]; } }
        }
    }
};
struct EpiPlain {
    static constexpr bool PERM = true;
    bf16_t* O; int ld;
    __device__ __forceinline__ void operator()(const f32x4 (&acc)[2][2][4][2], const Unit& u, int wr, int wc, int fr, int fq) const {
        const size_t row0 = (size_t)u.pm * 256 + wr * 64 + fr; const int c0 = u.pn * 256 + wc * 32 + 8 * fq;
#pragma unroll
        for (int ai = 0; ai < 2; ++ai)
#pragma unroll
            for (int m = 0; m < 4; ++m)
#pragma unroll
                for (int bj = 0; bj < 2; ++bj) *(u32x4*)(O + (row0 + ai * 128 + 16 * m) * ld + c0 + bj * 128) = pack8(acc[ai][bj][m][0], acc[ai][bj][m][1]);
    }
};
struct OrderFn {
    int bid;
    __device__ bool next(int i, Unit& u) const { if (i >= 1) return false; const int half = bid >> 7, t = bid & 127; u.pm = (t >> 3) + 16 * half; u.pn = (t & 7) + 8 * half; u.ko = 0; return true; }
};
struct EpiPcs {
    static constexpr bool PERM = true;
    bf16_t* P; float scale;
    __device__ __forceinline__ void operator()(const f32x4 (&acc)[2][2][4][2], const Unit& u, int wr, int wc, int fr, int fq) const {
        const size_t row0 = (size_t)(u.pm >> 4) * 4096 + (size_t)(u.pm & 15) * 256 + wr * 64 + fr; const int c0 = (u.pn & 7) * 256 + wc * 32 + 8 * fq;
#pragma unroll
        for (int ai = 0; ai < 2; ++ai)
#pragma unroll
            for (int m = 0; m < 4; ++m)
#pragma unroll
                for (int bj = 0; bj < 2; ++bj) *(u32x4*)(P + (row0 + ai * 128 + 16 * m) * 2048 + c0 + bj * 128) = pack8(acc[ai][bj][m][0] * scale, acc[ai][bj][m][1] * scale);
    }
};
__device__ __forceinline__ void fold_phase(const Frame& F, const bf16_t* AB, bf16_t* BF, int w0, int nw) {
    const int gw = F.bid * NWAVES + F.wave - w0; if (gw < 0 || gw >= nw) return;
    LAS float* scr = (LAS float*)(F.lds + 4096 + F.wave * (64 * 65 * 4));
    const int lane = F.lane, rr = lane >> 3, c8 = (lane & 7) * 8;
    for (int it = gw; it < 2 * 2 * 66 * 16; it += nw) {
        const int half = it / 2112, r0 = it % 2112, b = r0 / 1056, r = r0 % 1056, kb = r / 16, cb = r % 16;
        const int ch = cb * 64 + c8, g = ch >> 8, l = ch & 255;
        const bf16_t* base = AB + (size_t)b * SB * 2048 + g * 512 + half * 256 + l;
        u32x4 p0[8], p1[8];
#pragma unroll
        for (int jj = 0; jj < 8; ++jj) { const int kk = kb * 64 + jj * 8 + rr; const u32x4 z = {0u, 0u, 0u, 0u};
            const bool v0 = half == 0 ? (kk <= 4096) : (kk >= 1 && kk <= 4095), v1 = (kk >= 1 && kk <= 4095);
            p0[jj] = v0 ? *(const u32x4*)(base + (size_t)kk * 2048) : z; p1[jj] = v1 ? *(const u32x4*)(base + (size_t)(8192 - kk) * 2048) : z; }
        const float sg = half == 0 ? 1.f : -1.f;
#pragma unroll
        for (int jj = 0; jj < 8; ++jj) { const int j = jj * 8 + rr; LAS float* dst = scr + j * 65 + c8;
            const unsigned a[4] = {p0[jj].x, p0[jj].y, p0[jj].z, p0[jj].w}, m[4] = {p1[jj].x, p1[jj].y, p1[jj].z, p1[jj].w};
#pragma unroll
            for (int i = 0; i < 4; ++i) { dst[2 * i] = bf_lo(a[i]) + sg * bf_lo(m[i]); dst[2 * i + 1] = bf_hi(a[i]) + sg * bf_hi(m[i]); } }
        LDS_WAIT(); asm volatile("" ::: "memory");
#pragma unroll
        for (int t = 0; t < 8; ++t) { const int cr = (lane >> 3) + 8 * t, k8 = (lane & 7) * 8; float v[8];
#pragma unroll
            for (int i = 0; i < 8; ++i) v[i] = scr[(k8 + i) * 65 + cr];
            u32x4 o; o.x = cvt_pk_bf16(v[0], v[1]); o.y = cvt_pk_bf16(v[2], v[3]); o.z = cvt_pk_bf16(v[4], v[5]); o.w = cvt_pk_bf16(v[6], v[7]);
            *(u32x4*)(BF + ((size_t)half * 2048 + b * 1024 + cb * 64 + cr) * FKP + kb * 64 + k8) = o; }
        LDS_WAIT(); asm volatile("" ::: "memory");
    }
}
__device__ __forceinline__ void f4096_phase(const Frame& F, const bf16_t* AB, float* F4, int item, float scale) {
    const int b = item >> 4, cb = item & 15, lane = F.lane, rr = lane >> 3, c8 = (lane & 7) * 8;
    const int ch = cb * 64 + c8, g = ch >> 8, l = ch & 255;
    const bf16_t* base = AB + ((size_t)b * SB + F.wave * 1024 + rr) * 2048 + g * 512 + l;
    float acc[8] = {0.f, 0.f, 0.f, 0.f, 0.f, 0.f, 0.f, 0.f};
#pragma unroll 8
    for (int i = 0; i < 128; ++i) { const u32x4 v = *(const u32x4*)(base + (size_t)(8 * i) * 2048);
        acc[0] += bf_lo(v.x); acc[1] += bf_hi(v.x); acc[2] += bf_lo(v.y); acc[3] += bf_hi(v.y); acc[4] += bf_lo(v.z); acc[5] += bf_hi(v.z); acc[6] += bf_lo(v.w); acc[7] += bf_hi(v.w); }
    const float sg = (rr & 1) ? -1.f : 1.f;
#pragma unroll
    for (int i = 0; i < 8; ++i) { float v = acc[i] * sg; v += __shfl_xor(v, 8); v += __shfl_xor(v, 16); v += __shfl_xor(v, 32); acc[i] = v; }
    LAS float* red = (LAS float*)F.lds;
    __syncthreads();
    if (lane < 8) {
#pragma unroll
        for (int i = 0; i < 8; ++i) red[F.wave * 64 + lane * 8 + i] = acc[i]; }
    __syncthreads();
    if (F.tid < 64) { float s = 0.f;
#pragma unroll
        for (int w = 0; w < 8; ++w) s += red[w * 64 + F.tid];
        F4[b * 1024 + cb * 64 + F.tid] = s * scale; }
    __syncthreads();
}
__device__ __forceinline__ void fnet_finish_phase(const Frame& F, const bf16_t* PCS, const float* F4, const bf16_t* G1, bf16_t* Y1) {
    const int gw = F.bid * NWAVES + F.wave, NGW = F.G * NWAVES; const int ch = F.lane * 16;
    for (int it = gw; it < 2 * 1024; it += NGW) { const int b = it >> 10, k0 = (it & 1023) * 4;
        u32x4 pc[4][2], ps[4][2], ga[4][2], gb[4][2];
#pragma unroll
        for (int i = 0; i < 4; ++i) { const int k = k0 + i; const int km = k ? 8192 - k : 0;
#pragma unroll
            for (int hh = 0; hh < 2; ++hh) { pc[i][hh] = *(const u32x4*)(PCS + (size_t)k * 2048 + b * 1024 + ch + hh * 8); ps[i][hh] = *(const u32x4*)(PCS + (size_t)(4096 + k) * 2048 + b * 1024 + ch + hh * 8);
                ga[i][hh] = *(const u32x4*)(G1 + ((size_t)b * SB + k) * 4096 + 3072 + ch + hh * 8); gb[i][hh] = *(const u32x4*)(G1 + ((size_t)b * SB + km) * 4096 + 3072 + ch + hh * 8); } }
#pragma unroll
        for (int i = 0; i < 4; ++i) { const int k = k0 + i; const size_t ya = ((size_t)b * SB + k) * 4096 + 3072 + ch, yb = ((size_t)b * SB + (8192 - k)) * 4096 + 3072 + ch;
#pragma unroll
            for (int hh = 0; hh < 2; ++hh) { u32x4 oa, ob;
#pragma unroll
                for (int j = 0; j < 4; ++j) { const float cl = bf_lo(pc[i][hh][j]), chh = bf_hi(pc[i][hh][j]), sl = bf_lo(ps[i][hh][j]), sh = bf_hi(ps[i][hh][j]);
                    oa[j] = cvt_pk_bf16((cl - sl) * bf_lo(ga[i][hh][j]), (chh - sh) * bf_hi(ga[i][hh][j])); ob[j] = cvt_pk_bf16((cl + sl) * bf_lo(gb[i][hh][j]), (chh + sh) * bf_hi(gb[i][hh][j])); }
                *(u32x4*)(Y1 + ya + hh * 8) = oa; if (k) *(u32x4*)(Y1 + yb + hh * 8) = ob; } }
    }
    if (gw < 2) { const int b = gw; const size_t ya = ((size_t)b * SB + 4096) * 4096 + 3072 + ch;
#pragma unroll
        for (int hh = 0; hh < 2; ++hh) { const u32x4 g = *(const u32x4*)(G1 + ya + hh * 8); const f32x4 f0 = *(const f32x4*)(F4 + b * 1024 + ch + hh * 8), f1 = *(const f32x4*)(F4 + b * 1024 + ch + hh * 8 + 4);
            f32x4 x0 = f0, x1 = f1; x0[0] *= bf_lo(g.x); x0[1] *= bf_hi(g.x); x0[2] *= bf_lo(g.y); x0[3] *= bf_hi(g.y); x1[0] *= bf_lo(g.z); x1[1] *= bf_hi(g.z); x1[2] *= bf_lo(g.w); x1[3] *= bf_hi(g.w);
            *(u32x4*)(Y1 + ya + hh * 8) = pack8(x0, x1); } }
}
__device__ __forceinline__ void gla_finish_phase(const Frame& F, const bf16_t* O0, const bf16_t* O1, const bf16_t* O2, const bf16_t* O3, const bf16_t* G1, const float* on_g, bf16_t* Y1) {
    const int base = F.bid * (NB * S / 256);
    const f32x4 o0 = *(const f32x4*)(on_g + F.lane * 8), o1 = *(const f32x4*)(on_g + F.lane * 8 + 4);
    for (int i0 = F.wave; i0 < NB * S / 256; i0 += 8) {
        const int ml = base + i0; const size_t row = (size_t)(ml / S) * SB + (ml % S);
        u32x4 pa[6], pb[6], pc[6], pd[6], gg[6];
#pragma unroll
        for (int h = 0; h < 6; ++h) { const size_t ix = row * 3072 + h * 512 + F.lane * 8;
            pa[h] = *(const u32x4*)(O0 + ix); pb[h] = *(const u32x4*)(O1 + ix); pc[h] = *(const u32x4*)(O2 + ix); pd[h] = *(const u32x4*)(O3 + ix);
            gg[h] = *(const u32x4*)(G1 + row * 4096 + h * 512 + F.lane * 8); }
#pragma unroll
        for (int h = 0; h < 6; ++h) { float v[8];
#pragma unroll
            for (int j = 0; j < 4; ++j) { v[2 * j] = (bf_lo(pa[h][j]) + bf_lo(pb[h][j])) + (bf_lo(pc[h][j]) + bf_lo(pd[h][j])); v[2 * j + 1] = (bf_hi(pa[h][j]) + bf_hi(pb[h][j])) + (bf_hi(pc[h][j]) + bf_hi(pd[h][j])); }
            float ss = 0.f;
#pragma unroll
            for (int i = 0; i < 8; ++i) ss += v[i] * v[i];
            const float rs = 1.0f / sqrtf(wave_sum(ss) * (1.f / 512.f) + EPS);
            f32x4 x0 = (f32x4){v[0], v[1], v[2], v[3]} * rs * o0, x1 = (f32x4){v[4], v[5], v[6], v[7]} * rs * o1; const u32x4 g = gg[h];
            x0[0] *= bf_lo(g.x); x0[1] *= bf_hi(g.x); x0[2] *= bf_lo(g.y); x0[3] *= bf_hi(g.y); x1[0] *= bf_lo(g.z); x1[1] *= bf_hi(g.z); x1[2] *= bf_lo(g.w); x1[3] *= bf_hi(g.w);
            *(u32x4*)(Y1 + row * 4096 + h * 512 + F.lane * 8) = pack8(x0, x1); }
    }
}
__device__ __forceinline__ void final_norm_phase(const Frame& F, float* out, const float* fg) {
    const int base = F.bid * (NB * S / 256);
    for (int i0 = F.wave; i0 < NB * S / 256; i0 += 16) {
        const int rot = (F.bid * 5) & 63;
        f32x4* xa = (f32x4*)(out + (size_t)(base + ((i0 + rot) & 63)) * D) + F.lane; f32x4* xb = (f32x4*)(out + (size_t)(base + ((i0 + 8 + rot) & 63)) * D) + F.lane;
        f32x4 va[16], vb[16]; float sa = 0.f, sb = 0.f;
#pragma unroll
        for (int j = 0; j < 16; ++j) va[j] = __builtin_nontemporal_load(xa + 64 * j);
#pragma unroll
        for (int j = 0; j < 16; ++j) vb[j] = __builtin_nontemporal_load(xb + 64 * j);
#pragma unroll
        for (int j = 0; j < 16; ++j) sa += (va[j].x * va[j].x + va[j].y * va[j].y) + (va[j].z * va[j].z + va[j].w * va[j].w);
#pragma unroll
        for (int j = 0; j < 16; ++j) sb += (vb[j].x * vb[j].x + vb[j].y * vb[j].y) + (vb[j].z * vb[j].z + vb[j].w * vb[j].w);
        const float rsa = 1.0f / sqrtf(wave_sum(sa) * (1.f / D) + EPS), rsb = 1.0f / sqrtf(wave_sum(sb) * (1.f / D) + EPS);
#pragma unroll
        for (int j = 0; j < 16; ++j) { const f32x4 gg = *(const f32x4*)(fg + 4 * (F.lane + 64 * j)); __builtin_nontemporal_store(va[j] * rsa * gg, xa + 64 * j); __builtin_nontemporal_store(vb[j] * rsb * gg, xb + 64 * j); }
    }
}
}
namespace fk {
constexpr int NC2 = SB / 32;
__device__ __forceinline__ size_t gla_idx2(int dir, int b, int h, int c) { return (size_t)(((dir * 2 + b) * 6 + h) * NC2 + c); }
__device__ __forceinline__ int swz4(int x) { return (0x1320 >> (4 * x)) & 3; }
__device__ __forceinline__ void gla_prep_unit(const Frame& F, const Args& a, int b, int h, int ci) {
    unsigned char* ws = a.ws;
    const bf16_t* QK1 = (const bf16_t*)(ws + WS_QK1); const float* GD = (const float*)(ws + WS_GD);
    bf16_t* QT = (bf16_t*)(ws + WS_QT); bf16_t* KT = (bf16_t*)(ws + WS_KT); bf16_t* AT = (bf16_t*)(ws + WS_AT); float* GAM = (float*)(ws + WS_GAM);
    const int tid = F.tid, lane = F.lane, wid = F.wave;
    const size_t r0 = (size_t)b * SB + 64 * ci;
    LAS float* gds = (LAS float*)(F.lds);
    LAS bf16_t* qs = (LAS bf16_t*)(F.lds + 8192);
    LAS bf16_t* ks = (LAS bf16_t*)(F.lds + 8192 + 33792);
    LAS bf16_t* ktl = (LAS bf16_t*)(F.lds + 8192 + 2 * 33792);
    __syncthreads();
    *(LAS f32x4*)(gds + tid * 4) = *(const f32x4*)(GD + (r0 + (tid >> 3)) * 32 + (tid & 7) * 4);
    __syncthreads();
    if (a.var & 8) return;
    const int r32 = lane & 31, hi = lane >> 5, d = 32 * wid + r32;
#pragma unroll
    for (int dir = 0; dir < 2; ++dir) {
        constexpr float L2E = 1.4426950408889634f;
        const float* wg = a.in[dir ? 18 : 16] + h * 256 + d; const float bias = a.in[dir ? 19 : 17][h * 256 + d] * L2E;
        float wgv[8];
#pragma unroll
        for (int kk = 0; kk < 8; ++kk) wgv[kk] = wg[(2 * kk + hi) * 1536] * L2E;
        u32x4 rq[4], rk[4];
#pragma unroll
        for (int i = 0; i < 4; ++i) { const int q = tid + 512 * i, tok = q >> 5, dc = q & 31; const bf16_t* src = QK1 + (r0 + tok) * 3072 + h * 256 + dc * 8;
            rq[i] = *(const u32x4*)src; rk[i] = *(const u32x4*)(src + 1536); }
        float cum[2][16], last[2];
#pragma unroll
        for (int tt = 0; tt < 2; ++tt) {
            f32x16 z;
#pragma unroll
            for (int r = 0; r < 16; ++r) z[r] = bias;
            const LAS float* gp = gds + (tt * 32 + r32) * 32 + 16 * dir + hi;
#pragma unroll
            for (int kk = 0; kk < 8; ++kk) z = __builtin_amdgcn_mfma_f32_32x32x2f32(gp[2 * kk], wgv[kk], z, 0, 0, 0);
            float lg[16];
#pragma unroll
            for (int r = 0; r < 16; ++r) lg[r] = (fminf(z[r], 0.f) - __builtin_amdgcn_logf(1.f + __builtin_amdgcn_exp2f(-fabsf(z[r])))) * 0.0625f;
            float T[4], PT[4];
#pragma unroll
            for (int q = 0; q < 4; ++q) {
                if (dir == 0) { lg[4 * q + 1] += lg[4 * q]; lg[4 * q + 2] += lg[4 * q + 1]; lg[4 * q + 3] += lg[4 * q + 2]; T[q] = lg[4 * q + 3]; }
                else { lg[4 * q + 2] += lg[4 * q + 3]; lg[4 * q + 1] += lg[4 * q + 2]; lg[4 * q] += lg[4 * q + 1]; T[q] = lg[4 * q]; }
                PT[q] = __shfl_xor(T[q], 32); }
            float offs[4];
            if (dir == 0) { float run = 0.f;
#pragma unroll
                for (int q = 0; q < 4; ++q) { const float t0 = hi ? PT[q] : T[q], t1 = hi ? T[q] : PT[q]; offs[q] = run + (hi ? t0 : 0.f); run += t0 + t1; }
                last[tt] = run; }
            else { float run = 0.f;
#pragma unroll
                for (int q = 3; q >= 0; --q) { const float t0 = hi ? PT[q] : T[q], t1 = hi ? T[q] : PT[q]; offs[q] = run + (hi ? 0.f : t1); run += t0 + t1; }
                last[tt] = run; }
#pragma unroll
            for (int r = 0; r < 16; ++r) cum[tt][r] = lg[r] + offs[r >> 2];
        }
#pragma unroll
        for (int i = 0; i < 4; ++i) { const int q = tid + 512 * i, tok = q >> 5, dc = q & 31; *(LAS u32x4*)(qs + tok * 264 + dc * 8) = rq[i]; *(LAS u32x4*)(ks + tok * 264 + dc * 8) = rk[i]; }
        float el[2];
#pragma unroll
        for (int tt = 0; tt < 2; ++tt) { el[tt] = __builtin_amdgcn_exp2f(last[tt]); if (hi == 0) GAM[gla_idx2(dir, b, h, 2 * ci + tt) * 256 + d] = el[tt]; }
        __syncthreads();
#pragma unroll
        for (int tt = 0; tt < 2; ++tt)
#pragma unroll
            for (int j = 0; j < 8; ++j) { float kh2[2]; const int tl0 = ((2 * j) & 3) + 8 * ((2 * j) >> 2) + 4 * hi;
#pragma unroll
                for (int u = 0; u < 2; ++u) { const int t = 32 * tt + tl0 + u; const float e1 = __builtin_amdgcn_exp2f(cum[tt][2 * j + u]), e2 = __builtin_amdgcn_rcpf(e1);
                    const float qv = bf2f(qs[t * 264 + d]), kv = bf2f(ks[t * 264 + d]); const float kt = kv * e2;
                    qs[t * 264 + d] = (bf16_t)(cvt_pk_bf16(qv * e1, 0.f) & 0xffffu); ks[t * 264 + d] = (bf16_t)(cvt_pk_bf16(kt, 0.f) & 0xffffu); kh2[u] = kt * el[tt]; }
                *(LAS unsigned*)(ktl + (tt * 256 + d) * 34 + tl0) = cvt_pk_bf16(kh2[0], kh2[1]); }
        __syncthreads();
#pragma unroll
        for (int i = 0; i < 4; ++i) { const int q = tid + 512 * i, t2 = q >> 10, rem = q & 1023, dd = rem >> 2, c4 = rem & 3; const LAS unsigned* src = (const LAS unsigned*)(ktl + (t2 * 256 + dd) * 34 + c4 * 8);
            *(u32x4*)(KT + gla_idx2(dir, b, h, 2 * ci + t2) * 8192 + dd * 32 + c4 * 8) = (u32x4){src[0], src[1], src[2], src[3]}; }
#pragma unroll
        for (int i = 0; i < 4; ++i) { const int q = tid + 512 * i, t2 = q >> 10, rem = q & 1023, tl = rem >> 5, pc = rem & 31, blk = pc >> 2, gg = pc & 3;
            const LAS u32x2* s0 = (const LAS u32x2*)(qs + (32 * t2 + tl) * 264 + blk * 32 + 4 * gg); const LAS u32x2* s1 = (const LAS u32x2*)(qs + (32 * t2 + tl) * 264 + blk * 32 + 16 + 4 * gg);
            const u32x2 lo = *s0, hi2 = *s1;
            *(u32x4*)(QT + gla_idx2(dir, b, h, 2 * ci + t2) * 8192 + (blk >> 2) * 4096 + tl * 128 + (pc & 15) * 8) = (u32x4){lo.x, lo.y, hi2.x, hi2.y}; }
        if (wid < 2) { f32x16 acc = {};
#pragma unroll
            for (int kk = 0; kk < 16; ++kk) { const bf16x8 A = *(const LAS bf16x8*)(qs + (wid * 32 + r32) * 264 + kk * 16 + hi * 8), Bv = *(const LAS bf16x8*)(ks + (wid * 32 + r32) * 264 + kk * 16 + hi * 8);
                acc = __builtin_amdgcn_mfma_f32_32x32x16_bf16(A, Bv, acc, 0, 0, 0); }
            bf16_t* at = AT + gla_idx2(dir, b, h, 2 * ci + wid) * 1024;
#pragma unroll
            for (int r = 0; r < 16; ++r) { const int itok = (r & 3) + 8 * (r >> 2) + 4 * hi; const bool keep = dir ? (r32 >= itok) : (r32 <= itok);
                at[itok * 32 + r32] = (bf16_t)(cvt_pk_bf16(keep ? acc[r] : 0.f, 0.f) & 0xffffu); } }
        __syncthreads();
    }
}
__device__ __forceinline__ void gla_prep_phase(const Frame& F, const Args& a) {
    for (int u = F.bid; u < NB * 6 * NCH; u += F.G) { const int ci = u % NCH, bh = u / NCH; gla_prep_unit(F, a, bh / 6, bh % 6, ci); }
}
#ifndef SC_SYNC
#define SC_SYNC 0
#endif
template <int NBE>
__device__ __forceinline__ void gla_scan_wg(const Frame& F, const Args& a, int dir, int b, int h, int dhalf, int esl) {
    constexpr int SC_QT = 0, SC_KT = 8192, SC_VT = 16384, SC_AT = SC_VT + 8192 * NBE, SC_GAM = SC_AT + 2048, SC_STAGE = SC_GAM + 512, SC_NS = NBE == 2 ? 4 : 5, EW = 128 * NBE;
    unsigned char* ws = a.ws;
    const bf16_t* QT = (const bf16_t*)(ws + WS_QT); const bf16_t* KT = (const bf16_t*)(ws + WS_KT); const bf16_t* AT = (const bf16_t*)(ws + WS_AT); const float* GAM = (const float*)(ws + WS_GAM);
    const bf16_t* VT = (const bf16_t*)(ws + WS_VT);
    bf16_t* O = (bf16_t*)(ws + (dir ? (dhalf ? WS_O11 : WS_O10) : (dhalf ? WS_O01 : WS_O00)));
    const int lane = F.lane, wid = F.wave, c = lane & 15, g = lane >> 4;
    LAS unsigned char* lds = F.lds;
    unsigned qsrc, ksrc, vsrc[NBE], asrc;
    { const int P = wid * 64 + lane;
      { const int r = P >> 4, sp = P & 15; qsrc = (unsigned)(dhalf * 4096 + r * 128 + (sp ^ (r & 15)) * 8); }
      { const int dd = P >> 2, sp = P & 3; ksrc = (unsigned)(dhalf * 4096 + dd * 32 + (sp ^ swz4((dd >> 2) & 3)) * 8); }
#pragma unroll
      for (int be = 0; be < NBE; ++be) { const int Pv = (wid + 8 * be) * 64 + lane; const int e = Pv >> 2, sp = Pv & 3; vsrc[be] = (unsigned)((esl * EW + e) * 32 + (sp ^ swz4((e >> 2) & 3)) * 8); }
      { const int i = (P >> 2) & 31, sp = P & 3; asrc = (unsigned)(i * 32 + (sp ^ swz4((i >> 2) & 3)) * 8); } }
    const int sw = swz4(c >> 2);
    const int q_rd = c * 256;
    const int k_rd = SC_KT + c * 64 + ((g ^ sw) * 16);
    const int v_rd = SC_VT + (16 * wid + c) * 64 + ((g ^ sw) * 16);
    const int a_rd = SC_AT + c * 64 + ((g ^ sw) * 16);
    const int g_rd = SC_GAM + 16 * g;
    f32x4 St[NBE][8];
#pragma unroll
    for (int be = 0; be < NBE; ++be)
#pragma unroll
        for (int t = 0; t < 8; ++t) St[be][t] = (f32x4){0.f, 0.f, 0.f, 0.f};
#define SC_CI(s) (dir ? (NC2 - 1 - (s)) : (((s) + 256) % NC2))
#define SC_DMA(slot, ci_) do { const size_t x_ = gla_idx2(dir, b, h, (ci_)); const int so_ = (slot) * SC_STAGE; \
        __builtin_amdgcn_global_load_lds((const unsigned*)(QT + x_ * 8192 + qsrc), (LAS unsigned*)(lds + so_ + SC_QT + wid * 1024), 16, 0, 0); \
        __builtin_amdgcn_global_load_lds((const unsigned*)(KT + x_ * 8192 + ksrc), (LAS unsigned*)(lds + so_ + SC_KT + wid * 1024), 16, 0, 0); \
        _Pragma("unroll") for (int be = 0; be < NBE; ++be) \
            __builtin_amdgcn_global_load_lds((const unsigned*)(VT + ((size_t)((b * 6 + h) * NC2 + (ci_))) * 16384 + vsrc[be]), (LAS unsigned*)(lds + so_ + SC_VT + (wid + 8 * be) * 1024), 16, 0, 0); \
        if (wid < 2) __builtin_amdgcn_global_load_lds((const unsigned*)(AT + x_ * 1024 + asrc), (LAS unsigned*)(lds + so_ + SC_AT + wid * 1024), 16, 0, 0); \
        if (wid == 2) { if (lane < 32) __builtin_amdgcn_global_load_lds((const unsigned*)(GAM + x_ * 256 + dhalf * 128 + lane * 4), (LAS unsigned*)(lds + so_ + SC_GAM), 16, 0, 0); } } while (0)
    __syncthreads();
#pragma unroll
    for (int p = 0; p < SC_NS - 1; ++p) SC_DMA(p, SC_CI(p));
    for (int s = 0; s < NC2; ++s) {
        const int ci = SC_CI(s); const int so = (s % SC_NS) * SC_STAGE;
        if (s < SC_NS || SC_SYNC || (a.var & 56)) __builtin_amdgcn_s_waitcnt(0x0F70);
        else if (NBE == 1) { if (wid < 3) __builtin_amdgcn_s_waitcnt(0x4F74); else __builtin_amdgcn_s_waitcnt(0x4F71); }
        else { if (wid < 3) __builtin_amdgcn_s_waitcnt(0x4F76); else __builtin_amdgcn_s_waitcnt(0x4F74); }
        __builtin_amdgcn_s_barrier(); asm volatile("" ::: "memory");
        if (!(a.var & 8)) { const int sn = s + SC_NS - 1; const int cn = SC_CI(sn < NC2 ? sn : NC2 - 1); SC_DMA(sn % SC_NS, cn); }
        if (a.var & 16) continue;
        bf16x8 vf[NBE], qf[4][2], af[2], kf[8]; f32x4 gmv[8];
#pragma unroll
        for (int be = 0; be < NBE; ++be) vf[be] = *(const LAS bf16x8*)(lds + so + v_rd + be * 8192);
#pragma unroll
        for (int ks = 0; ks < 4; ++ks) { const int chk = ((4 * ks + g) ^ c) * 16;
#pragma unroll
            for (int tt = 0; tt < 2; ++tt) qf[ks][tt] = *(const LAS bf16x8*)(lds + so + SC_QT + q_rd + tt * 4096 + chk); }
        if (dhalf == 0) {
#pragma unroll
            for (int tt = 0; tt < 2; ++tt) af[tt] = *(const LAS bf16x8*)(lds + so + a_rd + tt * 1024); }
#pragma unroll
        for (int t = 0; t < 8; ++t) { kf[t] = *(const LAS bf16x8*)(lds + so + k_rd + t * 1024); gmv[t] = *(const LAS f32x4*)(lds + so + g_rd + t * 64); }
        __builtin_amdgcn_sched_barrier(0);
#pragma unroll
        for (int be = 0; be < NBE; ++be) {
            f32x4 oT[2] = {(f32x4){0.f, 0.f, 0.f, 0.f}, (f32x4){0.f, 0.f, 0.f, 0.f}};
#pragma unroll
            for (int ks = 0; ks < 4; ++ks) {
                u32x4 aw; aw.x = cvt_pk_bf16(St[be][2 * ks][0], St[be][2 * ks][1]); aw.y = cvt_pk_bf16(St[be][2 * ks][2], St[be][2 * ks][3]);
                aw.z = cvt_pk_bf16(St[be][2 * ks + 1][0], St[be][2 * ks + 1][1]); aw.w = cvt_pk_bf16(St[be][2 * ks + 1][2], St[be][2 * ks + 1][3]);
                const bf16x8 Af = *reinterpret_cast<bf16x8*>(&aw);
#pragma unroll
                for (int tt = 0; tt < 2; ++tt) oT[tt] = __builtin_amdgcn_mfma_f32_16x16x32_bf16(Af, qf[ks][tt], oT[tt], 0, 0, 0); }
            if (dhalf == 0) {
#pragma unroll
                for (int tt = 0; tt < 2; ++tt) oT[tt] = __builtin_amdgcn_mfma_f32_16x16x32_bf16(vf[be], af[tt], oT[tt], 0, 0, 0); }
            if (!(a.var & 32)) { bf16_t* orow = O + ((size_t)b * SB + 32 * ci + c) * 3072 + h * 512 + esl * EW + be * 128 + 16 * wid + 4 * g;
#pragma unroll
              for (int tt = 0; tt < 2; ++tt) { u32x2 w; w.x = cvt_pk_bf16(oT[tt][0], oT[tt][1]); w.y = cvt_pk_bf16(oT[tt][2], oT[tt][3]); *(u32x2*)(orow + (size_t)(16 * tt) * 3072) = w; } }
#pragma unroll
            for (int t = 0; t < 8; ++t) St[be][t] = __builtin_amdgcn_mfma_f32_16x16x32_bf16(kf[t], vf[be], St[be][t] * gmv[t], 0, 0, 0);
        }
    }
    __builtin_amdgcn_s_waitcnt(0x0F70); __syncthreads();
#undef SC_CI
#undef SC_DMA
}
}
namespace fk {
constexpr int NPHASE = 14;
__global__ void __launch_bounds__(NTHR, 2) fwd(Args args) {
    extern __shared__ __attribute__((aligned(16))) unsigned char lds_raw[];
    Frame F; F.lds = (LAS unsigned char*)lds_raw; F.tid = threadIdx.x; F.lane = F.tid & 63; F.wave = __builtin_amdgcn_readfirstlane(F.tid >> 6); F.G = gridDim.x; F.bid = blockIdx.x;
    unsigned char* ws = args.ws;
    volatile LAS unsigned* MISC = (volatile LAS unsigned*)(F.lds + LDS_MISC);
    if (F.tid < 64) MISC[F.tid] = 0u;
    __syncthreads();
    const int lo = args.ph_lo, hi = args.ph_hi;
    XcdBarrier bar; bar.bar = (unsigned*)(ws + WS_CTL) + CW_BAR; bar.x = 0; bar.st = MISC + 8;
    if (hi - lo > 1) bar = xcd_barrier_post((unsigned*)(ws + WS_CTL) + CW_BAR, MISC + 8);
#ifndef PHMASK
#define PHMASK 0xFFFF
#endif
#define IN(k) (((PHMASK >> (k)) & 1) && lo <= (k) && (k) < hi)
#define SEAM(k) do { if (IN(k) && IN((k) + 1)) xcd_barrier(bar); } while (0)
    float* mod = (float*)(ws + WS_MOD);
    float* x1c = (float*)(ws + WS_X1C);
    LAS float* XCH = (LAS float*)(F.lds + LDS_X);
    if (IN(0)) { p0_prologue(F, args); }
    SEAM(0);
    if (IN(1)) { hnorm_phase(F, args.in[0], args.in[2], args.in[4], mod, (bf16_t*)(ws + WS_H)); }
    SEAM(1);
    if (IN(2)) {
        Gemm g{(const bf16_t*)(ws + WS_H), (const bf16_t*)(ws + WS_W1T), 4096, 4096, 4096}; Order S_; S_.init(NPANEL, 35, F.G, F.bid, 0);
        EpiL0 E{(bf16_t*)(ws + WS_A1), (bf16_t*)(ws + WS_CQKV), (bf16_t*)(ws + WS_G0), (bf16_t*)(ws + WS_KR), (float*)(ws + WS_SSQ), args.in[8], args.in[9],
                (const float*)(ws + WS_ROPEA), (const float*)(ws + WS_ROPEB), XCH};
        gemm_phase<EpiL0>(F.lds + LDS_STAGE, g, S_, E);
        late_convert(F, args, 6 * NWAVES, (F.G - 6) * NWAVES, 0);
    }
    SEAM(2);
    if (IN(3)) {
        { Gemm g{(const bf16_t*)(ws + WS_CQKV), (const bf16_t*)(ws + WS_WUQ), 1024, 1536, 1024}; Order S_; S_.init(NPANEL, 12, F.G, F.bid, 0);
          EpiUp<0> E{(bf16_t*)(ws + WS_QB), 3072, (const float*)(ws + WS_SSQ), (const float*)(ws + WS_ROPEB)};
          gemm_phase<EpiUp<0>>(F.lds + LDS_STAGE, g, S_, E); }
        { Gemm g{(const bf16_t*)(ws + WS_CQKV) + 1024, (const bf16_t*)(ws + WS_WUKV), 512, 1536, 512}; Order S_; S_.init(NPANEL, 16, F.G, F.bid, 0);
          EpiUp<1> E{(bf16_t*)(ws + WS_KVB), 4096, (const float*)(ws + WS_SSQ), (const float*)(ws + WS_ROPEB)};
          gemm_phase<EpiUp<1>>(F.lds + LDS_STAGE, g, S_, E); }
    }
    SEAM(3);
    if (IN(4)) { attn_phase(F, args, lds_raw); }
    SEAM(4);
    if (IN(5)) {
        Gemm g{(const bf16_t*)(ws + WS_Y0), (const bf16_t*)(ws + WS_WO), 4096, 4096, 4096}; Order S_; S_.init(NPANEL, 16, F.G, F.bid, 0);
        EpiRes E{args.in[0], args.in[2], mod, args.out, x1c};
        gemm_phase<EpiRes>(F.lds + LDS_STAGE, g, S_, E);
        late_convert(F, args, 32 * NWAVES, (F.G - 32) * NWAVES, 1);
    }
    SEAM(5);
    const float* mod1 = mod + 3 * 12288;
    if (IN(6)) { hnorm_phase(F, args.out, x1c, args.in[4] + D, mod1, (bf16_t*)(ws + WS_H)); }
    SEAM(6);
    if (IN(7)) {
        Gemm g{(const bf16_t*)(ws + WS_H), (const bf16_t*)(ws + WS_W4T), 4096, 4096, 4096}; Order S_; S_.init(NPANEL, 45, F.G, F.bid, 0);
        EpiL1 E{(bf16_t*)(ws + WS_QK1), (bf16_t*)(ws + WS_VT), (bf16_t*)(ws + WS_U1), (bf16_t*)(ws + WS_G1), (float*)(ws + WS_GD), args.var & 1, F.lds + 131072};
        gemm_phase<EpiL1>(F.lds + LDS_STAGE, g, S_, E);
    }
    SEAM(7);
    if (IN(8)) {
        if (!(args.var & 1)) gla_prep_phase(F, args);
        __syncthreads();
        if (!(args.var & 2)) {
        int k8 = 256; asm volatile("" : "+s"(k8));
        Gemm g{(const bf16_t*)(ws + WS_U1), (const bf16_t*)(ws + WS_CS), k8, 256, 256}; Order S_; S_.init(M * 4 / 256, 2, F.G, F.bid, 0);
        EpiPlain E{(bf16_t*)(ws + WS_AB), 512};
        gemm_phase<EpiPlain>(F.lds + LDS_STAGE, g, S_, E); }
    }
    SEAM(8);
    if (IN(9)) {
#ifndef SCAN_NBE
#define SCAN_NBE 1
#endif
        constexpr int NSCAN = 192 / SCAN_NBE;
        const int x = F.bid & 7, j = F.bid >> 3;
        if (j < NSCAN / 8) { if (!(args.var & 1)) { constexpr int SPC = 8 / SCAN_NBE; const int combo = x * 3 + j / SPC, sub = j % SPC;
            gla_scan_wg<SCAN_NBE>(F, args, combo / 12, (combo % 12) / 6, combo % 6, sub / (SPC / 2), sub % (SPC / 2)); } }
        else { const int fw = F.bid - NSCAN;
            if (!(args.var & 2)) { if (fw < 32) f4096_phase(F, (const bf16_t*)(ws + WS_AB), (float*)(ws + WS_F4096), fw, 1.0f / 1448.1546878700494f);
                fold_phase(F, (const bf16_t*)(ws + WS_AB), (bf16_t*)(ws + WS_BF), NSCAN * NWAVES, (256 - NSCAN) * NWAVES); }
            if (!(args.var & 4)) dm_gen(F, (bf16_t*)(ws + WS_DM), fw, 256 - NSCAN);
            wo2_convert(F, args, NSCAN * NWAVES, (256 - NSCAN) * NWAVES); }
    }
    SEAM(9);
    if (IN(10)) {
        Gemm g{(const bf16_t*)(ws + WS_DM), (const bf16_t*)(ws + WS_BF), FKP, FKP, FKP}; OrderFn S_{F.bid};
        EpiPcs E{(bf16_t*)(ws + WS_PCS), 1.0f / 1448.1546878700494f};
        gemm_phase<EpiPcs>(F.lds + LDS_STAGE, g, S_, E);
        gla_finish_phase(F, (const bf16_t*)(ws + WS_O00), (const bf16_t*)(ws + WS_O01), (const bf16_t*)(ws + WS_O10), (const bf16_t*)(ws + WS_O11), (const bf16_t*)(ws + WS_G1), args.in[20], (bf16_t*)(ws + WS_Y1));
    }
    SEAM(10);
    if (IN(11)) { fnet_finish_phase(F, (const bf16_t*)(ws + WS_PCS), (const float*)(ws + WS_F4096), (const bf16_t*)(ws + WS_G1), (bf16_t*)(ws + WS_Y1)); }
    SEAM(11);
    if (IN(12)) {
        Gemm g{(const bf16_t*)(ws + WS_Y1), (const bf16_t*)(ws + WS_WO2), 4096, 4096, 4096}; Order S_; S_.init(64, 16, F.G, F.bid, 1);
        EpiRes E{args.out, x1c, mod1, args.out, x1c};
        gemm_phase<EpiRes>(F.lds + LDS_STAGE, g, S_, E);
    }
    SEAM(12);
    if (IN(13)) { final_norm_phase(F, args.out, args.in[22]); }
#undef IN
#undef SEAM
}

static int g_state = 0;
static bool host_init(int n_in, size_t ws_size) {
    if (g_state == 0) {
        g_state = -1;
        if (n_in != 23 || ws_size < WS_TOTAL) { fprintf(stderr, "kernel_launch: n_in %d ws %zu (need %zu)\n", n_in, ws_size, (size_t)WS_TOTAL); return false; }
        int dev = 0, cus = 0;
        if (hipGetDevice(&dev) != hipSuccess || hipDeviceGetAttribute(&cus, hipDeviceAttributeMultiprocessorCount, dev) != hipSuccess || cus != 256) { fprintf(stderr, "kernel_launch: needs a 256-CU device (got %d)\n", cus); return false; }
        if (hipFuncSetAttribute((const void*)fwd, hipFuncAttributeMaxDynamicSharedMemorySize, LDS_BYTES) != hipSuccess) { fprintf(stderr, "hipFuncSetAttribute(fwd) failed\n"); return false; }
        int per_cu = 0;
        if (hipOccupancyMaxActiveBlocksPerMultiprocessor(&per_cu, (const void*)fwd, NTHR, LDS_BYTES) != hipSuccess || per_cu < 1) fprintf(stderr, "kernel_launch: occupancy query reports %d blocks per CU\n", per_cu);
        (void)hipGetLastError();
#if MODE != 4 && MODE != 3 && MODE != 5
        if (hipFuncSetAttribute((const void*)orc::k_attn, hipFuncAttributeMaxDynamicSharedMemorySize, 160 * 1024 - 256) != hipSuccess) { fprintf(stderr, "hipFuncSetAttribute(k_attn) failed\n"); return false; }
#endif
        g_state = 1;
    }
    return g_state > 0;
}
static void launch_phases(void* const* d_in, void* d_out, void* d_ws, hipStream_t stream, int lo, int hi, bool one_launch, int var = 0) {
    (void)hipMemsetAsync((char*)d_ws + WS_CTL, 0, MiB, stream);
    Args a{};
    for (int i = 0; i < 23; ++i) a.in[i] = (const float*)d_in[i];
    a.out = (float*)d_out; a.ws = (unsigned char*)d_ws; a.var = var;
    if (one_launch) { a.ph_lo = lo; a.ph_hi = hi; hipLaunchKernelGGL(fwd, dim3(256), dim3(NTHR), LDS_BYTES, stream, a); }
    else for (int p = lo; p < hi; ++p) { a.ph_lo = p; a.ph_hi = p + 1; hipLaunchKernelGGL(fwd, dim3(256), dim3(NTHR), LDS_BYTES, stream, a); }
    const hipError_t le = hipPeekAtLastError();
    if (le != hipSuccess) fprintf(stderr, "kernel_launch: launch failed: %s\n", hipGetErrorName(le));
}
}

#ifndef MODE
#define MODE 1
#endif
extern "C" void kernel_launch(void* const* d_in, const int* in_sizes, int n_in, void* d_out, int out_size, void* d_ws, size_t ws_size, hipStream_t stream) {
    if (!fk::host_init(n_in, ws_size)) return;
#if MODE != 4 && MODE != 3 && MODE != 5
    const orc::Ptrs p = orc::ptrs(d_in); (void)p;
#endif
#if MODE == 0
    orc::setup(p, (unsigned char*)d_ws, stream); orc::layer0(p, (float*)d_out, (unsigned char*)d_ws, stream); orc::layer1(p, (float*)d_out, (unsigned char*)d_ws, stream);
#elif MODE == 1
    fk::launch_phases(d_in, d_out, d_ws, stream, 0, 6, false);
    orc::setup(p, (unsigned char*)d_ws, stream); orc::layer1(p, (float*)d_out, (unsigned char*)d_ws, stream);
#elif MODE == 2
    orc::setup(p, (unsigned char*)d_ws, stream); orc::layer0(p, (float*)d_out, (unsigned char*)d_ws, stream);
    fk::launch_phases(d_in, d_out, d_ws, stream, 0, 1, false); fk::launch_phases(d_in, d_out, d_ws, stream, 6, 14, false);
#elif MODE == 3
    fk::launch_phases(d_in, d_out, d_ws, stream, 0, 14, false);
#elif MODE == 5
    { const int lst[] = {PHLIST}; for (unsigned i = 0; i < sizeof(lst) / sizeof(lst[0]); ++i) fk::launch_phases(d_in, d_out, d_ws, stream, lst[i] % 100, lst[i] % 100 + 1, false, lst[i] / 100); }
#elif MODE == 4
    fk::launch_phases(d_in, d_out, d_ws, stream, 0, 14, true);
#endif
}
```

Before: 7.623 ms.

## Add experimental attention pipelines and change K swizzle and MLA up-projection ordering

Adds several compile-time-gated attention body variants: a PV/softmax interleave, a triple-buffered body, and DMA and ping-pong bodies. It also adds a bf16 residual tail, staggered weight conversion, and probe flags that skip parts of the attention work. With the default settings these stay off. What does change by default is the K LDS swizzle, which now uses a 16-row pattern for the 256-byte pitch, and the MLA kv up-projection tile order, which is rotated by 128 blocks. Those two changes are meant to cut LDS bank conflicts and to spread load across blocks, at the cost of much more dead code.

```diff
diff --git a/kernel.hip b/kernel.hip
--- a/kernel.hip
+++ b/kernel.hip
@@ -1,4 +1,5 @@
 #define MODE 4
+#define ATT_PP 0
 #include <hip/hip_runtime.h>
 #include <cstdio>
 #include <cstdint>
@@ -589,6 +590,42 @@
     }
 };
 
+struct EpiResB {
+    static constexpr bool PERM = false;
+    const float* xlat; const float* modl; bf16_t* o;
+    __device__ __forceinline__ void operator()(const f32x4 (&acc)[2][2][4][2], const Unit& u, int wr, int wc, int fr, int fq) const {
+        const int b = u.pm / PPB, pb = u.pm % PPB;
+        const size_t r0 = (size_t)b * S + 256 * pb;
+        const float* src = xlat + r0 * D; bf16_t* dst = o + r0 * D;
+        const float* gt = modl + (size_t)b * 12288 + 2 * D;
+        const int rowl0 = wr * 64 + fr, col0 = u.pn * 256 + wc * 32 + 4 * fq;
+        f32x4 gv[2][2];
+#pragma unroll
+        for (int bj = 0; bj < 2; ++bj)
+#pragma unroll
+            for (int n = 0; n < 2; ++n) gv[bj][n] = *(const f32x4*)(gt + col0 + bj * 128 + n * 16);
+#pragma unroll
+        for (int ai = 0; ai < 2; ++ai)
+#pragma unroll
+            for (int m = 0; m < 4; ++m) { const size_t off = (size_t)(ai * 128 + rowl0 + 16 * m) * D + col0;
+#pragma unroll
+                for (int bj = 0; bj < 2; ++bj)
+#pragma unroll
+                    for (int n = 0; n < 2; ++n) { const f32x4 xs = *(const f32x4*)(src + off + bj * 128 + n * 16); const f32x4 h = xs + gv[bj][n] * acc[ai][bj][m][n];
+                        u32x2 w; w.x = cvt_pk_bf16(h.x, h.y); w.y = cvt_pk_bf16(h.z, h.w); *(u32x2*)(dst + off + bj * 128 + n * 16) = w; }
+                if (m & 1) asm volatile("" ::: "memory"); }
+    }
+};
+
+#ifndef ATT_PVSM_A
+#define ATT_PVSM_A 0
+#endif
+#ifndef ATT_PVSM_B
+#define ATT_PVSM_B 0
+#endif
+#ifndef ATT_PRIO
+#define ATT_PRIO 0
+#endif
 namespace att {
 using bf16 = unsigned short;
 constexpr int   D = 128, NW = 8, QBLK = 32, KVBLK = 64;
@@ -596,6 +633,7 @@
 constexpr size_t SHM_V = KVBLK * D * 2;
 #define KSWZ(row, colB) ((row) * 256 + ((colB) ^ (((row) & 7) << 4)))
 #define SBAR() __builtin_amdgcn_sched_barrier(0)
+#define PIN(x) asm volatile("" : "+v"(x))
 __device__ __forceinline__ int crow(int r, int hi) { return (r & 3) + 8 * (r >> 2) + 4 * hi; }
 __device__ __forceinline__ unsigned cvtpk(float lo, float hi) {
   unsigned r; asm volatile("v_cvt_pk_bf16_f32 %0, %1, %2" : "=v"(r) : "v"(lo), "v"(hi)); return r;
@@ -634,7 +672,19 @@
   PK4(p0, 0, pa0); PK4(p0, 8, pa1); PK4(p1, 0, pa2); PK4(p1, 8, pa3);
 #undef PK4
 }
-#define KSWZP(row, colB, KP) ((row) * (KP) + ((colB) ^ (((row) & 7) << 4)))
+__device__ __forceinline__ void fin_nop(f32x16& p0, f32x16& p1, bf16x8& pa0, bf16x8& pa1, bf16x8& pa2, bf16x8& pa3) {
+#define PK4(P, BASE, OUT) do { unsigned a0 = cvtpk(P[BASE + 0], P[BASE + 1]), a1 = cvtpk(P[BASE + 2], P[BASE + 3]);   \
+    unsigned b0 = cvtpk(P[BASE + 4], P[BASE + 5]), b1 = cvtpk(P[BASE + 6], P[BASE + 7]);                              \
+    auto r0 = __builtin_amdgcn_permlane32_swap(a0, b0, false, false); auto r1 = __builtin_amdgcn_permlane32_swap(a1, b1, false, false); \
+    u32x4 w = {r0[0], r1[0], r0[1], r1[1]}; OUT = *reinterpret_cast<bf16x8*>(&w); } while (0)
+  PK4(p0, 0, pa0); PK4(p0, 8, pa1); PK4(p1, 0, pa2); PK4(p1, 8, pa3);
+#undef PK4
+}
+#ifndef ATT_KSW15
+#define ATT_KSW15 1
+#endif
+#define KSWZK(row, KP) (ATT_KSW15 ? ((KP) == 256 ? ((row) & 15) : (((row) >> 1) & 7)) : ((row) & 7))
+#define KSWZP(row, colB, KP) ((row) * (KP) + ((colB) ^ (KSWZK(row, KP) << 4)))
 template <int DQK, int NQR> __device__ __forceinline__ void qkt(f32x16& p0, f32x16& p1, const bf16* Ks, const bf16x8* qr, int r32, int hi, const char* qx) {
   p0 = f32x16{}; p1 = f32x16{};
   for (int d0 = NQR; d0 < DQK / 16; ++d0) { int cb = (d0 * 16 + hi * 8) * 2;
@@ -660,26 +710,184 @@
   const s16x4 l2 = tr_read<v_rd_off(D0, 2, 0)>(vb), h2 = tr_read<v_rd_off(D0, 2, 1)>(vb), l3 = tr_read<v_rd_off(D0, 3, 0)>(vb), h3 = tr_read<v_rd_off(D0, 3, 1)>(vb);
   asm volatile("s_waitcnt lgkmcnt(0)" ::: "memory"); SBAR();
 #define PK(L, H) (bf16x8){L[0], L[1], L[2], L[3], H[0], H[1], H[2], H[3]}
+#if ATT_PRIO
+  __builtin_amdgcn_s_setprio(1);
+#endif
   od = __builtin_amdgcn_mfma_f32_32x32x16_bf16(pa0, PK(l0, h0), od, 0, 0, 0);
   od = __builtin_amdgcn_mfma_f32_32x32x16_bf16(pa1, PK(l1, h1), od, 0, 0, 0);
   od = __builtin_amdgcn_mfma_f32_32x32x16_bf16(pa2, PK(l2, h2), od, 0, 0, 0);
   od = __builtin_amdgcn_mfma_f32_32x32x16_bf16(pa3, PK(l3, h3), od, 0, 0, 0);
+#if ATT_PRIO
+  __builtin_amdgcn_s_setprio(0);
+#endif
 #undef PK
 }
 __device__ __forceinline__ void pv_d0(f32x16* o, int vb, bf16x8 pa0, bf16x8 pa1, bf16x8 pa2, bf16x8 pa3) {
   pv_one<0>(o[0], vb, pa0, pa1, pa2, pa3); pv_one<1>(o[1], vb, pa0, pa1, pa2, pa3); pv_one<2>(o[2], vb, pa0, pa1, pa2, pa3); pv_one<3>(o[3], vb, pa0, pa1, pa2, pa3);
 }
 
-template <typename TQ, int LDQ, int LDK, int LDO, int DQK, int LDK2, int SDEPTH, int NQR>
+struct VFrag { s16x4 l0, h0, l1, h1, l2, h2, l3, h3; };
+template <int D0> __device__ __forceinline__ void pv_rd(VFrag& f, int vb) {
+  f.l0 = tr_read<v_rd_off(D0, 0, 0)>(vb); f.h0 = tr_read<v_rd_off(D0, 0, 1)>(vb); f.l1 = tr_read<v_rd_off(D0, 1, 0)>(vb); f.h1 = tr_read<v_rd_off(D0, 1, 1)>(vb);
+  f.l2 = tr_read<v_rd_off(D0, 2, 0)>(vb); f.h2 = tr_read<v_rd_off(D0, 2, 1)>(vb); f.l3 = tr_read<v_rd_off(D0, 3, 0)>(vb); f.h3 = tr_read<v_rd_off(D0, 3, 1)>(vb);
+}
+__device__ __forceinline__ void pv_mm(f32x16& od, const VFrag& f, bf16x8 pa0, bf16x8 pa1, bf16x8 pa2, bf16x8 pa3) {
+#define PK(L, H) (bf16x8){L[0], L[1], L[2], L[3], H[0], H[1], H[2], H[3]}
+  od = __builtin_amdgcn_mfma_f32_32x32x16_bf16(pa0, PK(f.l0, f.h0), od, 0, 0, 0);
+  od = __builtin_amdgcn_mfma_f32_32x32x16_bf16(pa1, PK(f.l1, f.h1), od, 0, 0, 0);
+  od = __builtin_amdgcn_mfma_f32_32x32x16_bf16(pa2, PK(f.l2, f.h2), od, 0, 0, 0);
+  od = __builtin_amdgcn_mfma_f32_32x32x16_bf16(pa3, PK(f.l3, f.h3), od, 0, 0, 0);
+#undef PK
+}
+#define PVWAIT() do { asm volatile("s_waitcnt lgkmcnt(0)" ::: "memory"); SBAR(); } while (0)
+template <int DQK> __device__ __forceinline__ void pv_sm(f32x16* o, int vb, bf16x8 pa0, bf16x8 pa1, bf16x8 pa2, bf16x8 pa3, f32x16& p0, f32x16& p1, float& m_reg, float& mn, float& alpha) {
+  constexpr float SCALE = DQK == 128 ? 0.088388347648318440f : 0.072168783648703220f;
+  constexpr float C = SCALE * 1.4426950408889634f;
+  VFrag f;
+  pv_rd<0>(f, vb); PVWAIT();
+  pv_mm(o[0], f, pa0, pa1, pa2, pa3); pv_rd<1>(f, vb);
+  float pmax = p0[0]; for (int r = 1; r < 16; ++r) pmax = fmaxf(pmax, p0[r]); for (int r = 0; r < 16; ++r) pmax = fmaxf(pmax, p1[r]);
+  { auto rr = __builtin_amdgcn_permlane32_swap(__float_as_uint(pmax), __float_as_uint(pmax), false, false);
+    pmax = fmaxf(__uint_as_float(rr[0]), __uint_as_float(rr[1])); }
+  if (__builtin_expect(__all(pmax - m_reg <= THR / SCALE), 1)) { mn = m_reg; alpha = 1.f; }
+  else { mn = fmaxf(m_reg, pmax); alpha = __builtin_amdgcn_exp2f((m_reg - mn) * C); m_reg = mn; }
+  float mnC = -mn * C; PIN(mnC); PIN(alpha);
+  PVWAIT();
+  pv_mm(o[1], f, pa0, pa1, pa2, pa3); pv_rd<2>(f, vb);
+  { const f32x2 CC = {C, C}, MM = {mnC, mnC};
+    for (int r = 0; r < 8; ++r) { f32x2 t = {p0[2 * r], p0[2 * r + 1]}; t = t * CC + MM; PIN(t); p0[2 * r] = t[0]; p0[2 * r + 1] = t[1]; }
+    for (int r = 0; r < 8; ++r) { f32x2 t = {p1[2 * r], p1[2 * r + 1]}; t = t * CC + MM; PIN(t); p1[2 * r] = t[0]; p1[2 * r + 1] = t[1]; } }
+  PVWAIT();
+  pv_mm(o[2], f, pa0, pa1, pa2, pa3); pv_rd<3>(f, vb);
+  for (int r = 0; r < 8; ++r) { float t = __builtin_amdgcn_exp2f(p0[r]); PIN(t); p0[r] = t; }
+  PVWAIT();
+  pv_mm(o[3], f, pa0, pa1, pa2, pa3);
+  for (int r = 8; r < 16; ++r) { float t = __builtin_amdgcn_exp2f(p0[r]); PIN(t); p0[r] = t; }
+  SBAR();
+}
+
+template <typename TQ, int LDQ, int LDK, int LDO, int DQK, int LDK2, int SDEPTH, int NQR, int PRB = 0>
 __device__ __forceinline__ void attn_dense_body(const TQ* __restrict__ Qb, const bf16* __restrict__ Kh, const bf16* __restrict__ K2h, const bf16* __restrict__ Vh,
                                                 bf16* __restrict__ Ob, const bf16* __restrict__ Gb, int seq, char* lds) {
-  constexpr size_t SHM_K = 64 * DQK * 2; constexpr bool X = DQK == 192;
+  constexpr size_t SHM_K = 64 * DQK * 2; constexpr bool X = DQK == 192; constexpr bool PVSM = X ? (ATT_PVSM_B != 0) : (ATT_PVSM_A != 0);
   using St = Stage<bf16>; using SQ = Stage<TQ>;
   int tid_o = threadIdx.x; asm volatile("" : "+v"(tid_o));
   const int tid = tid_o, wid = __builtin_amdgcn_readfirstlane(tid >> 6), lane = tid & 63, r32 = lane & 31, hi = lane >> 5;
   bf16* V_lds = (bf16*)lds; bf16* K_lds = (bf16*)(lds + 2 * SHM_V);
   float* ws = (float*)(lds + 2 * SHM_V + 2 * SHM_K) + wid * 64; float* li_l = ws; float* al_l = ws + 32;
   float m_reg = -1e30f, l_reg = 0; f32x16 o[4] = {}; bf16x8 qr[NQR]; char* qx = lds + 2 * SHM_V + 2 * SHM_K + 2048 + wid * ((DQK / 16 - NQR) * 1024) + lane * 16;
+  const TQ* Qw = Qb + (long)(wid * QBLK + r32) * LDQ + hi * 8;
+#pragma unroll
+  for (int d0 = 0; d0 < NQR; ++d0) qr[d0] = SQ::tobf(SQ::ld8(Qw + d0 * 16));
+#pragma unroll
+  for (int d0 = NQR; d0 < DQK / 16; ++d0) *reinterpret_cast<bf16x8*>(qx + (d0 - NQR) * 1024) = SQ::tobf(SQ::ld8(Qw + d0 * 16));
+  const int sr = tid >> 4, sc = (tid & 15) * 8, vst0 = v_st(sr, sc), vst1 = v_st(32 + sr, sc);
+  const int vb0 = (int)(uintptr_t)V_lds + v_rd_base(lane);
+  const int sr2 = tid >> 3, sc2 = (tid & 7) * 8;
+  struct { typename St::T vs0, vs1, ks0, ks1, ks2; } sr_[SDEPTH];
+  constexpr int LDKP = (PRB & 32) ? 128 : LDK;
+  const unsigned voff = (unsigned)(sr * LDKP + sc) * 2u, k2off = (unsigned)(sr2 * LDK2 + sc2) * 2u;
+#define SLOAD(i, k0) do { const char* vb_ = (const char*)Vh + (size_t)(k0) * (LDKP * 2) + ((PRB & 32) ? (size_t)(k0) * 256 : 0); const char* kb_ = (const char*)Kh + (size_t)(k0) * (LDKP * 2); \
+    sr_[i].vs0 = *(const bf16x8*)(vb_ + voff); sr_[i].vs1 = *(const bf16x8*)(vb_ + 32 * LDKP * 2 + voff); \
+    sr_[i].ks0 = *(const bf16x8*)(kb_ + voff); sr_[i].ks1 = *(const bf16x8*)(kb_ + 32 * LDKP * 2 + voff); \
+    if constexpr (X) sr_[i].ks2 = *(const bf16x8*)((const char*)K2h + (size_t)(k0) * (LDK2 * 2) + k2off); } while (0)
+#define SWRITE(b, i) do { *(bf16x8*)((char*)V_lds + (b) * SHM_V + vst0) = St::tobf(sr_[i].vs0);          \
+    *(bf16x8*)((char*)V_lds + (b) * SHM_V + vst1) = St::tobf(sr_[i].vs1); int kc = sc * 2;               \
+    *(bf16x8*)((char*)K_lds + (b) * SHM_K + KSWZP(sr, kc, DQK * 2)) = St::tobf(sr_[i].ks0);                       \
+    *(bf16x8*)((char*)K_lds + (b) * SHM_K + KSWZP(32 + sr, kc, DQK * 2)) = St::tobf(sr_[i].ks1); \
+    if constexpr (X) *(bf16x8*)((char*)K_lds + (b) * SHM_K + KSWZP(sr2, 256 + sc2 * 2, DQK * 2)) = St::tobf(sr_[i].ks2); } while (0)
+#define SWAIT() do { if constexpr (SDEPTH == 2) { if constexpr (X) asm volatile("s_waitcnt vmcnt(5)" ::: "memory"); else asm volatile("s_waitcnt vmcnt(4)" ::: "memory"); } else asm volatile("s_waitcnt vmcnt(0)" ::: "memory"); } while (0)
+#define RESC(a) do { if (__any((a) < 1.f)) { if (hi == 0) al_l[r32] = (a); asm volatile("s_waitcnt lgkmcnt(0)" ::: "memory"); \
+    for (int d = 0; d < 4; ++d) for (int r = 0; r < 16; ++r) o[d][r] *= al_l[crow(r, hi)]; } } while (0)
+#define QKT_(P0, P1, KS) do { if constexpr ((PRB & 8) != 0) { P0 = f32x16{}; P1 = f32x16{}; for (int r_ = 0; r_ < 16; ++r_) { float t0_ = P0[r_], t1_ = P1[r_]; PIN(t0_); PIN(t1_); P0[r_] = t0_; P1[r_] = t1_; } } \
+    else qkt<DQK, NQR>(P0, P1, KS, qr, r32, hi, qx); } while (0)
+#define FIN_(P0, P1, AL) do { if constexpr ((PRB & 1) != 0) fin_nop(P0, P1, pa0, pa1, pa2, pa3); else finishSM(P0, P1, AL, l_reg, pa0, pa1, pa2, pa3); } while (0)
+#define PVS_(VB, P0, P1, MN, AL) do { \
+    if constexpr ((PRB & 4) != 0) { if constexpr ((PRB & 1) != 0) { MN = 0.f; AL = 1.f; } else partialSM<DQK>(P0, P1, m_reg, MN, AL); } \
+    else if constexpr ((PRB & 1) != 0) { pv_d0(o, VB, pa0, pa1, pa2, pa3); MN = 0.f; AL = 1.f; } \
+    else if constexpr (PVSM) pv_sm<DQK>(o, VB, pa0, pa1, pa2, pa3, P0, P1, m_reg, MN, AL); \
+    else { pv_d0(o, VB, pa0, pa1, pa2, pa3); partialSM<DQK>(P0, P1, m_reg, MN, AL); } } while (0)
+#define WGB_() do { if constexpr ((PRB & 2) == 0) __syncthreads(); } while (0)
+#define SLD_(i, k0) do { if constexpr ((PRB & 16) == 0) SLOAD(i, k0); } while (0)
+#define SWR_(bb, i) do { if constexpr ((PRB & 16) == 0) { SWAIT(); SWRITE(bb, i); } } while (0)
+  f32x16 pA0, pA1, pB0, pB1; float mnA, mnB, alA, alB; bf16x8 pa0, pa1, pa2, pa3; const int NT = seq / KVBLK;
+  constexpr int SE = 0, SO = SDEPTH - 1;
+  SLOAD(SE, 0); asm volatile("s_waitcnt vmcnt(0)" ::: "memory"); SWRITE(0, SE); __syncthreads();
+  qkt<DQK, NQR>(pA0, pA1, K_lds, qr, r32, hi, qx); partialSM<DQK>(pA0, pA1, m_reg, mnA, alA);
+  SLOAD(SO, KVBLK); if constexpr (SDEPTH == 2) { if (2 < NT) SLOAD(SE, 2 * KVBLK); }
+  SWAIT(); SWRITE(1, SO); __syncthreads();
+  for (int j = 1; j + 1 < NT; j += 2) {
+    SBAR(); QKT_(pB0, pB1, (bf16*)((char*)K_lds + SHM_K));
+    FIN_(pA0, pA1, alA); SBAR();
+    SLD_(SO, (j + SDEPTH) * KVBLK); SBAR();
+    PVS_(vb0, pB0, pB1, mnB, alB);
+    WGB_(); SWR_(0, SE);
+    RESC(alB); WGB_();
+    SBAR(); QKT_(pA0, pA1, K_lds);
+    FIN_(pB0, pB1, alB); SBAR();
+    if (SDEPTH == 1 || j + 3 < NT) SLD_(SE, (j + 1 + SDEPTH) * KVBLK); SBAR();
+    PVS_(vb0 + (int)SHM_V, pA0, pA1, mnA, alA);
+    WGB_(); SWR_(1, SO);
+    RESC(alA); WGB_();
+  }
+  SBAR(); qkt<DQK, NQR>(pB0, pB1, (bf16*)((char*)K_lds + SHM_K), qr, r32, hi, qx);
+  finishSM(pA0, pA1, alA, l_reg, pa0, pa1, pa2, pa3); SBAR();
+  if constexpr (PVSM) pv_sm<DQK>(o, vb0, pa0, pa1, pa2, pa3, pB0, pB1, m_reg, mnB, alB); else { pv_d0(o, vb0, pa0, pa1, pa2, pa3); partialSM<DQK>(pB0, pB1, m_reg, mnB, alB); }
+  __syncthreads(); RESC(alB);
+  finishSM(pB0, pB1, alB, l_reg, pa0, pa1, pa2, pa3); SBAR();
+  pv_d0(o, vb0 + (int)SHM_V, pa0, pa1, pa2, pa3);
+  if (hi == 0) li_l[r32] = l_reg; asm volatile("s_waitcnt lgkmcnt(0)" ::: "memory");
+  float rli[16];
+#pragma unroll
+  for (int r = 0; r < 16; ++r) rli[r] = __builtin_amdgcn_rcpf(li_l[crow(r, hi)]);
+  __syncthreads();
+  {
+    char* ep = lds + wid * 8704;
+    int lane_e = hi * 4 * 272 + r32 * 2; asm volatile("" : "+v"(lane_e));
+#pragma unroll
+    for (int r = 0; r < 16; ++r) { const int ro = ((r & 3) + 8 * (r >> 2)) * 272;
+#pragma unroll
+      for (int d0 = 0; d0 < 4; ++d0) *(unsigned short*)(ep + lane_e + ro + d0 * 64) = (unsigned short)(cvtpk(o[d0][r] * rli[r], 0.f) & 0xffffu); }
+    asm volatile("s_waitcnt lgkmcnt(0)" ::: "memory");
+    int lane_q = lane; asm volatile("" : "+v"(lane_q));
+    const int row0 = lane_q >> 4, ch = lane_q & 15;
+    unsigned short* Yw = Ob + (long)(wid * QBLK + row0) * LDO + ch * 8; const unsigned short* Gw = Gb + (long)(wid * QBLK + row0) * LDO + ch * 8;
+#pragma unroll
+    for (int hf = 0; hf < 2; ++hf) { u32x4 gv[4], ov[4];
+#pragma unroll
+      for (int i = 0; i < 4; ++i) gv[i] = *(const u32x4*)(Gw + (long)(4 * (4 * hf + i)) * LDO);
+#pragma unroll
+      for (int i = 0; i < 4; ++i) ov[i] = *(const u32x4*)(ep + (row0 + 4 * (4 * hf + i)) * 272 + ch * 16);
+#pragma unroll
+      for (int i = 0; i < 4; ++i) { u32x4 w;
+#pragma unroll
+        for (int j = 0; j < 4; ++j) { const float lo = __uint_as_float(ov[i][j] << 16) * __uint_as_float(gv[i][j] << 16), hi2 = __uint_as_float(ov[i][j] & 0xffff0000u) * __uint_as_float(gv[i][j] & 0xffff0000u); w[j] = cvtpk(lo, hi2); }
+        *(u32x4*)(Yw + (long)(4 * (4 * hf + i)) * LDO) = w; }
+      asm volatile("" ::: "memory"); }
+  }
+  __syncthreads();
+#undef SLOAD
+#undef SWRITE
+#undef SWAIT
+#undef RESC
+#undef QKT_
+#undef FIN_
+#undef PVS_
+#undef WGB_
+#undef SLD_
+#undef SWR_
+}
+
+template <typename TQ, int LDQ, int LDK, int LDO, int DQK, int LDK2, int SDEPTH, int NQR>
+__device__ __forceinline__ void attn_dense_body3(const TQ* __restrict__ Qb, const bf16* __restrict__ Kh, const bf16* __restrict__ K2h, const bf16* __restrict__ Vh,
+                                                bf16* __restrict__ Ob, const bf16* __restrict__ Gb, int seq, char* lds) {
+  constexpr size_t SHM_K = 64 * DQK * 2; constexpr bool X = DQK == 192;
+  using St = Stage<bf16>; using SQ = Stage<TQ>;
+  int tid_o = threadIdx.x; asm volatile("" : "+v"(tid_o));
+  const int tid = tid_o, wid = __builtin_amdgcn_readfirstlane(tid >> 6), lane = tid & 63, r32 = lane & 31, hi = lane >> 5;
+  bf16* V_lds = (bf16*)lds; bf16* K_lds = (bf16*)(lds + 3 * SHM_V);
+  float* ws = (float*)(lds + 3 * SHM_V + 3 * SHM_K) + wid * 64; float* li_l = ws; float* al_l = ws + 32;
+  float m_reg = -1e30f, l_reg = 0; f32x16 o[4] = {}; bf16x8 qr[NQR]; char* qx = lds + 3 * SHM_V + 3 * SHM_K + 2048 + wid * ((DQK / 16 - NQR) * 1024) + lane * 16;
   const TQ* Qw = Qb + (long)(wid * QBLK + r32) * LDQ + hi * 8;
 #pragma unroll
   for (int d0 = 0; d0 < NQR; ++d0) qr[d0] = SQ::tobf(SQ::ld8(Qw + d0 * 16));
@@ -703,31 +911,24 @@
 #define RESC(a) do { if (__any((a) < 1.f)) { if (hi == 0) al_l[r32] = (a); asm volatile("s_waitcnt lgkmcnt(0)" ::: "memory"); \
     for (int d = 0; d < 4; ++d) for (int r = 0; r < 16; ++r) o[d][r] *= al_l[crow(r, hi)]; } } while (0)
   f32x16 pA0, pA1, pB0, pB1; float mnA, mnB, alA, alB; bf16x8 pa0, pa1, pa2, pa3; const int NT = seq / KVBLK;
-  constexpr int SE = 0, SO = SDEPTH - 1;
-  SLOAD(SE, 0); asm volatile("s_waitcnt vmcnt(0)" ::: "memory"); SWRITE(0, SE); __syncthreads();
+  SLOAD(0, 0); asm volatile("s_waitcnt vmcnt(0)" ::: "memory"); SWRITE(0, 0);
+  SLOAD(0, KVBLK); asm volatile("s_waitcnt vmcnt(0)" ::: "memory"); SWRITE(1, 0); __syncthreads();
   qkt<DQK, NQR>(pA0, pA1, K_lds, qr, r32, hi, qx); partialSM<DQK>(pA0, pA1, m_reg, mnA, alA);
-  SLOAD(SO, KVBLK); if constexpr (SDEPTH == 2) { if (2 < NT) SLOAD(SE, 2 * KVBLK); }
-  SWAIT(); SWRITE(1, SO); __syncthreads();
-  for (int j = 1; j + 1 < NT; j += 2) {
-    SBAR(); qkt<DQK, NQR>(pB0, pB1, (bf16*)((char*)K_lds + SHM_K), qr, r32, hi, qx);
-    finishSM(pA0, pA1, alA, l_reg, pa0, pa1, pa2, pa3); SBAR();
-    SLOAD(SO, (j + SDEPTH) * KVBLK); SBAR();
-    pv_d0(o, vb0, pa0, pa1, pa2, pa3); partialSM<DQK>(pB0, pB1, m_reg, mnB, alB);
-    __syncthreads(); SWAIT(); SWRITE(0, SE);
-    RESC(alB); __syncthreads();
-    SBAR(); qkt<DQK, NQR>(pA0, pA1, K_lds, qr, r32, hi, qx);
-    finishSM(pB0, pB1, alB, l_reg, pa0, pa1, pa2, pa3); SBAR();
-    if (SDEPTH == 1 || j + 3 < NT) SLOAD(SE, (j + 1 + SDEPTH) * KVBLK); SBAR();
-    pv_d0(o, vb0 + (int)SHM_V, pa0, pa1, pa2, pa3); partialSM<DQK>(pA0, pA1, m_reg, mnA, alA);
-    __syncthreads(); SWAIT(); SWRITE(1, SO);
-    RESC(alA); __syncthreads();
+  if (2 < NT) SLOAD(0, 2 * KVBLK);
+  if constexpr (SDEPTH == 2) { if (3 < NT) SLOAD(1, 3 * KVBLK); }
+  int cur = 0, nxt = 1, wr = 2;
+#define HALF(t, SL, PC0, PC1, ALC, PN0, PN1, MNN, ALN) do { \
+    if ((t) + 2 < NT) { if (SDEPTH == 2 && (t) + 3 < NT) SWAIT(); else asm volatile("s_waitcnt vmcnt(0)" ::: "memory"); SWRITE(wr, SL); if ((t) + 2 + SDEPTH < NT) SLOAD(SL, ((t) + 2 + SDEPTH) * KVBLK); } \
+    SBAR(); if ((t) + 1 < NT) qkt<DQK, NQR>(PN0, PN1, (bf16*)((char*)K_lds + nxt * SHM_K), qr, r32, hi, qx); \
+    finishSM(PC0, PC1, ALC, l_reg, pa0, pa1, pa2, pa3); SBAR(); \
+    pv_d0(o, vb0 + cur * (int)SHM_V, pa0, pa1, pa2, pa3); \
+    if ((t) + 1 < NT) { partialSM<DQK>(PN0, PN1, m_reg, MNN, ALN); RESC(ALN); } \
+    __syncthreads(); { const int c_ = cur; cur = nxt; nxt = wr; wr = c_; } } while (0)
+  for (int t = 0; t < NT; t += 2) {
+    HALF(t, 0, pA0, pA1, alA, pB0, pB1, mnB, alB);
+    HALF(t + 1, (SDEPTH - 1), pB0, pB1, alB, pA0, pA1, mnA, alA);
   }
-  SBAR(); qkt<DQK, NQR>(pB0, pB1, (bf16*)((char*)K_lds + SHM_K), qr, r32, hi, qx);
-  finishSM(pA0, pA1, alA, l_reg, pa0, pa1, pa2, pa3); SBAR();
-  pv_d0(o, vb0, pa0, pa1, pa2, pa3); partialSM<DQK>(pB0, pB1, m_reg, mnB, alB);
-  __syncthreads(); RESC(alB);
-  finishSM(pB0, pB1, alB, l_reg, pa0, pa1, pa2, pa3); SBAR();
-  pv_d0(o, vb0 + (int)SHM_V, pa0, pa1, pa2, pa3);
+#undef HALF
   if (hi == 0) li_l[r32] = l_reg; asm volatile("s_waitcnt lgkmcnt(0)" ::: "memory");
   float rli[16];
 #pragma unroll
@@ -764,8 +965,223 @@
 #undef RESC
 }
 
-}
-
+template <typename TQ, int LDQ, int LDK, int LDO, int DQK, int LDK2, int SDEPTH, int NQR>
+__device__ __forceinline__ void attn_dense_body_dma(const TQ* __restrict__ Qb, const bf16* __restrict__ Kh, const bf16* __restrict__ K2h, const bf16* __restrict__ Vh,
+                                                bf16* __restrict__ Ob, const bf16* __restrict__ Gb, int seq, char* lds) {
+  constexpr size_t SHM_K = 64 * DQK * 2; constexpr bool X = DQK == 192; constexpr bool PVSM = X ? (ATT_PVSM_B != 0) : (ATT_PVSM_A != 0);
+  using St = Stage<bf16>; using SQ = Stage<TQ>;
+  int tid_o = threadIdx.x; asm volatile("" : "+v"(tid_o));
+  const int tid = tid_o, wid = __builtin_amdgcn_readfirstlane(tid >> 6), lane = tid & 63, r32 = lane & 31, hi = lane >> 5;
+  bf16* V_lds = (bf16*)lds; bf16* K_lds = (bf16*)(lds + 3 * SHM_V);
+  float* ws = (float*)(lds + 3 * SHM_V + 4 * SHM_K) + wid * 64; float* li_l = ws; float* al_l = ws + 32;
+  float m_reg = -1e30f, l_reg = 0; f32x16 o[4] = {}; bf16x8 qr[NQR]; char* qx = lds + 3 * SHM_V + 4 * SHM_K + 2048 + wid * ((DQK / 16 - NQR) * 1024) + lane * 16;
+  const TQ* Qw = Qb + (long)(wid * QBLK + r32) * LDQ + hi * 8;
+#pragma unroll
+  for (int d0 = 0; d0 < NQR; ++d0) qr[d0] = SQ::tobf(SQ::ld8(Qw + d0 * 16));
+#pragma unroll
+  for (int d0 = NQR; d0 < DQK / 16; ++d0) *reinterpret_cast<bf16x8*>(qx + (d0 - NQR) * 1024) = SQ::tobf(SQ::ld8(Qw + d0 * 16));
+  const int vb0 = (int)(uintptr_t)V_lds + v_rd_base(lane);
+  const unsigned ldsK = (unsigned)(uintptr_t)K_lds + wid * 1024u, ldsV = (unsigned)(uintptr_t)V_lds + wid * 1024u;
+  const char* kg = (const char*)Kh; const char* vg = (const char*)Vh;
+  unsigned koff = 0; const char* kp[3] = {nullptr, nullptr, nullptr}; unsigned kst[3] = {0, 0, 0};
+  if constexpr (!X) { const int krow = 4 * wid + (lane >> 4); koff = (unsigned)(krow * (LDK * 2) + (((lane & 15) ^ KSWZK(krow, 256)) << 4)); }
+  else {
+#pragma unroll
+    for (int i = 0; i < 3; ++i) { const int P = (wid + 8 * i) * 64 + lane, row = P / 24, slot = P - row * 24, cb = slot ^ KSWZK(row, 384);
+      if (cb < 16) { kp[i] = (const char*)Kh + (size_t)row * (LDK * 2) + cb * 16; kst[i] = 64 * LDK * 2; }
+      else { kp[i] = (const char*)K2h + (size_t)row * (LDK2 * 2) + (cb - 16) * 16; kst[i] = 64 * LDK2 * 2; } } }
+  unsigned voff; { const int st = 2 * wid + (lane >> 5), kk = (st >> 2) * 8 + ((lane & 31) >> 2), k = (kk & ~0xC) | ((kk & 4) << 1) | ((kk & 8) >> 1), c = (st & 3) * 32 + (lane & 3) * 8;
+    voff = (unsigned)(k * (LDK * 2) + c * 2); }
+#define GLDS(g, l) __builtin_amdgcn_global_load_lds((const unsigned*)(g), (LAS unsigned*)(l), 16, 0, 0)
+#define DMAK(bi) do { const unsigned kd_ = ldsK + (bi) * (unsigned)SHM_K; \
+    if constexpr (!X) { GLDS(kg + koff, kd_); GLDS(kg + 32 * LDK * 2 + koff, kd_ + 8192); kg += 64 * LDK * 2; } \
+    else { _Pragma("unroll") for (int i_ = 0; i_ < 3; ++i_) { GLDS(kp[i_], kd_ + i_ * 8192); kp[i_] += kst[i_]; } } } while (0)
+#define DMAV(bi) do { const unsigned vd_ = ldsV + (bi) * (unsigned)SHM_V; GLDS(vg + voff, vd_); GLDS(vg + 32 * LDK * 2 + voff, vd_ + 8192); vg += 64 * LDK * 2; } while (0)
+#define RESC(a) do { if (__any((a) < 1.f)) { if (hi == 0) al_l[r32] = (a); asm volatile("s_waitcnt lgkmcnt(0)" ::: "memory"); \
+    for (int d = 0; d < 4; ++d) for (int r = 0; r < 16; ++r) o[d][r] *= al_l[crow(r, hi)]; } } while (0)
+  f32x16 pA0, pA1, pB0, pB1; float mnA, mnB, alA, alB; bf16x8 pa0, pa1, pa2, pa3; const int NT = seq / KVBLK;
+  DMAK(0); DMAV(0); DMAK(1); DMAV(1); DMAK(2); asm volatile("s_waitcnt vmcnt(0)" ::: "memory"); __syncthreads();
+  qkt<DQK, NQR>(pA0, pA1, K_lds, qr, r32, hi, qx); partialSM<DQK>(pA0, pA1, m_reg, mnA, alA);
+  int vcur = 0, vnxt = 1, vwr = 2;
+#define HALF(t, FULL, PC0, PC1, ALC, PN0, PN1, MNN, ALN) do { \
+    if (FULL || (t) + 3 < NT) DMAK(((t) + 3) & 3); if (FULL || (t) + 2 < NT) DMAV(vwr); \
+    SBAR(); if (FULL || (t) + 1 < NT) qkt<DQK, NQR>(PN0, PN1, (bf16*)((char*)K_lds + (((t) + 1) & 3) * SHM_K), qr, r32, hi, qx); \
+    finishSM(PC0, PC1, ALC, l_reg, pa0, pa1, pa2, pa3); SBAR(); \
+    pv_d0(o, vb0 + vcur * (int)SHM_V, pa0, pa1, pa2, pa3); \
+    if (FULL || (t) + 1 < NT) { partialSM<DQK>(PN0, PN1, m_reg, MNN, ALN); RESC(ALN); } \
+    if (FULL || (t) + 3 < NT) { if constexpr (X) asm volatile("s_waitcnt vmcnt(5)" ::: "memory"); else asm volatile("s_waitcnt vmcnt(4)" ::: "memory"); } \
+    else if ((t) + 2 < NT) asm volatile("s_waitcnt vmcnt(2)" ::: "memory"); else asm volatile("s_waitcnt vmcnt(0)" ::: "memory"); \
+    __syncthreads(); { const int c_ = vcur; vcur = vnxt; vnxt = vwr; vwr = c_; } } while (0)
+  int t = 0;
+  for (; t + 5 < NT; t += 2) {
+    HALF(t, 1, pA0, pA1, alA, pB0, pB1, mnB, alB);
+    HALF(t + 1, 1, pB0, pB1, alB, pA0, pA1, mnA, alA);
+  }
+  for (; t < NT; t += 2) {
+    HALF(t, 0, pA0, pA1, alA, pB0, pB1, mnB, alB);
+    HALF(t + 1, 0, pB0, pB1, alB, pA0, pA1, mnA, alA);
+  }
+#undef HALF
+  if (hi == 0) li_l[r32] = l_reg; asm volatile("s_waitcnt lgkmcnt(0)" ::: "memory");
+  float rli[16];
+#pragma unroll
+  for (int r = 0; r < 16; ++r) rli[r] = __builtin_amdgcn_rcpf(li_l[crow(r, hi)]);
+  __syncthreads();
+  {
+    char* ep = lds + wid * 8704;
+    int lane_e = hi * 4 * 272 + r32 * 2; asm volatile("" : "+v"(lane_e));
+#pragma unroll
+    for (int r = 0; r < 16; ++r) { const int ro = ((r & 3) + 8 * (r >> 2)) * 272;
+#pragma unroll
+      for (int d0 = 0; d0 < 4; ++d0) *(unsigned short*)(ep + lane_e + ro + d0 * 64) = (unsigned short)(cvtpk(o[d0][r] * rli[r], 0.f) & 0xffffu); }
+    asm volatile("s_waitcnt lgkmcnt(0)" ::: "memory");
+    int lane_q = lane; asm volatile("" : "+v"(lane_q));
+    const int row0 = lane_q >> 4, ch = lane_q & 15;
+    unsigned short* Yw = Ob + (long)(wid * QBLK + row0) * LDO + ch * 8; const unsigned short* Gw = Gb + (long)(wid * QBLK + row0) * LDO + ch * 8;
+#pragma unroll
+    for (int hf = 0; hf < 2; ++hf) { u32x4 gv[4], ov[4];
+#pragma unroll
+      for (int i = 0; i < 4; ++i) gv[i] = *(const u32x4*)(Gw + (long)(4 * (4 * hf + i)) * LDO);
+#pragma unroll
+      for (int i = 0; i < 4; ++i) ov[i] = *(const u32x4*)(ep + (row0 + 4 * (4 * hf + i)) * 272 + ch * 16);
+#pragma unroll
+      for (int i = 0; i < 4; ++i) { u32x4 w;
+#pragma unroll
+        for (int j = 0; j < 4; ++j) { const float lo = __uint_as_float(ov[i][j] << 16) * __uint_as_float(gv[i][j] << 16), hi2 = __uint_as_float(ov[i][j] & 0xffff0000u) * __uint_as_float(gv[i][j] & 0xffff0000u); w[j] = cvtpk(lo, hi2); }
+        *(u32x4*)(Yw + (long)(4 * (4 * hf + i)) * LDO) = w; }
+      asm volatile("" ::: "memory"); }
+  }
+  __syncthreads();
+#undef DMAK
+#undef DMAV
+#undef GLDS
+#undef RESC
+}
+
+template <typename TQ, int LDQ, int LDK, int LDO, int DQK, int LDK2, int SDEPTH, int NQR>
+__device__ __forceinline__ void attn_dense_body_pp(const TQ* __restrict__ Qb, const bf16* __restrict__ Kh, const bf16* __restrict__ K2h, const bf16* __restrict__ Vh,
+                                                bf16* __restrict__ Ob, const bf16* __restrict__ Gb, int seq, char* lds) {
+  constexpr size_t SHM_K = 64 * DQK * 2; constexpr bool X = DQK == 192; constexpr bool PVSM = X ? (ATT_PVSM_B != 0) : (ATT_PVSM_A != 0);
+  using St = Stage<bf16>; using SQ = Stage<TQ>;
+  int tid_o = threadIdx.x; asm volatile("" : "+v"(tid_o));
+  const int tid = tid_o, wid = __builtin_amdgcn_readfirstlane(tid >> 6), lane = tid & 63, r32 = lane & 31, hi = lane >> 5;
+  bf16* V_lds = (bf16*)lds; bf16* K_lds = (bf16*)(lds + 3 * SHM_V);
+  float* ws = (float*)(lds + 3 * SHM_V + 4 * SHM_K) + wid * 64; float* li_l = ws; float* al_l = ws + 32;
+  float m_reg = -1e30f, l_reg = 0; f32x16 o[4] = {}; bf16x8 qr[NQR]; char* qx = lds + 3 * SHM_V + 4 * SHM_K + 2048 + wid * ((DQK / 16 - NQR) * 1024) + lane * 16;
+  const TQ* Qw = Qb + (long)(wid * QBLK + r32) * LDQ + hi * 8;
+#pragma unroll
+  for (int d0 = 0; d0 < NQR; ++d0) qr[d0] = SQ::tobf(SQ::ld8(Qw + d0 * 16));
+#pragma unroll
+  for (int d0 = NQR; d0 < DQK / 16; ++d0) *reinterpret_cast<bf16x8*>(qx + (d0 - NQR) * 1024) = SQ::tobf(SQ::ld8(Qw + d0 * 16));
+  const int vb0 = (int)(uintptr_t)V_lds + v_rd_base(lane);
+  const unsigned ldsK = (unsigned)(uintptr_t)K_lds + wid * 1024u, ldsV = (unsigned)(uintptr_t)V_lds + wid * 1024u;
+  const char* kg = (const char*)Kh; const char* vg = (const char*)Vh;
+  unsigned koff = 0; const char* kp[3] = {nullptr, nullptr, nullptr}; unsigned kst[3] = {0, 0, 0};
+  if constexpr (!X) { const int krow = 4 * wid + (lane >> 4); koff = (unsigned)(krow * (LDK * 2) + (((lane & 15) ^ KSWZK(krow, 256)) << 4)); }
+  else {
+#pragma unroll
+    for (int i = 0; i < 3; ++i) { const int P = (wid + 8 * i) * 64 + lane, row = P / 24, slot = P - row * 24, cb = slot ^ KSWZK(row, 384);
+      if (cb < 16) { kp[i] = (const char*)Kh + (size_t)row * (LDK * 2) + cb * 16; kst[i] = 64 * LDK * 2; }
+      else { kp[i] = (const char*)K2h + (size_t)row * (LDK2 * 2) + (cb - 16) * 16; kst[i] = 64 * LDK2 * 2; } } }
+  unsigned voff; { const int st = 2 * wid + (lane >> 5), kk = (st >> 2) * 8 + ((lane & 31) >> 2), k = (kk & ~0xC) | ((kk & 4) << 1) | ((kk & 8) >> 1), c = (st & 3) * 32 + (lane & 3) * 8;
+    voff = (unsigned)(k * (LDK * 2) + c * 2); }
+#define GLDS(g, l) __builtin_amdgcn_global_load_lds((const unsigned*)(g), (LAS unsigned*)(l), 16, 0, 0)
+#define DMAK(bi) do { const unsigned kd_ = ldsK + (bi) * (unsigned)SHM_K; \
+    if constexpr (!X) { GLDS(kg + koff, kd_); GLDS(kg + 32 * LDK * 2 + koff, kd_ + 8192); kg += 64 * LDK * 2; } \
+    else { _Pragma("unroll") for (int i_ = 0; i_ < 3; ++i_) { GLDS(kp[i_], kd_ + i_ * 8192); kp[i_] += kst[i_]; } } } while (0)
+#define DMAV(bi) do { const unsigned vd_ = ldsV + (bi) * (unsigned)SHM_V; GLDS(vg + voff, vd_); GLDS(vg + 32 * LDK * 2 + voff, vd_ + 8192); vg += 64 * LDK * 2; } while (0)
+#define RESC(a) do { if (__any((a) < 1.f)) { if (hi == 0) al_l[r32] = (a); asm volatile("s_waitcnt lgkmcnt(0)" ::: "memory"); \
+    for (int d = 0; d < 4; ++d) for (int r = 0; r < 16; ++r) o[d][r] *= al_l[crow(r, hi)]; } } while (0)
+  f32x16 p0, p1; float mn, al; bf16x8 pa0, pa1, pa2, pa3; const int NT = seq / KVBLK; const int grp = wid >> 2;
+  DMAK(0); DMAV(0); DMAK(1); DMAV(1); DMAK(2); asm volatile("s_waitcnt vmcnt(0)" ::: "memory"); __syncthreads();
+  qkt<DQK, NQR>(p0, p1, K_lds, qr, r32, hi, qx);
+  partialSM<DQK>(p0, p1, m_reg, mn, al); finishSM(p0, p1, al, l_reg, pa0, pa1, pa2, pa3);
+  if (grp) __syncthreads();
+  int vcur = 0, vnxt = 1, vwr = 2;
+#define MSEG(t, FULL) do { \
+    if (FULL || (t) + 3 < NT) DMAK(((t) + 3) & 3); if (FULL || (t) + 2 < NT) DMAV(vwr); \
+    SBAR(); if (FULL || (t) + 1 < NT) qkt<DQK, NQR>(p0, p1, (bf16*)((char*)K_lds + (((t) + 1) & 3) * SHM_K), qr, r32, hi, qx); \
+    pv_d0(o, vb0 + vcur * (int)SHM_V, pa0, pa1, pa2, pa3); \
+    if (FULL || (t) + 3 < NT) { if constexpr (X) asm volatile("s_waitcnt vmcnt(5)" ::: "memory"); else asm volatile("s_waitcnt vmcnt(4)" ::: "memory"); } \
+    else if ((t) + 2 < NT) asm volatile("s_waitcnt vmcnt(2)" ::: "memory"); else asm volatile("s_waitcnt vmcnt(0)" ::: "memory"); \
+    __syncthreads(); { const int c_ = vcur; vcur = vnxt; vnxt = vwr; vwr = c_; } } while (0)
+#define SSEG(t, FULL) do { \
+    if (FULL || (t) + 1 < NT) { partialSM<DQK>(p0, p1, m_reg, mn, al); RESC(al); finishSM(p0, p1, al, l_reg, pa0, pa1, pa2, pa3); } \
+    __syncthreads(); } while (0)
+  int t = 0;
+  for (; t + 3 < NT; ++t) { MSEG(t, 1); SSEG(t, 1); }
+  for (; t < NT; ++t) { MSEG(t, 0); SSEG(t, 0); }
+  if (!grp) __syncthreads();
+#undef MSEG
+#undef SSEG
+  if (hi == 0) li_l[r32] = l_reg; asm volatile("s_waitcnt lgkmcnt(0)" ::: "memory");
+  float rli[16];
+#pragma unroll
+  for (int r = 0; r < 16; ++r) rli[r] = __builtin_amdgcn_rcpf(li_l[crow(r, hi)]);
+  __syncthreads();
+  {
+    char* ep = lds + wid * 8704;
+    int lane_e = hi * 4 * 272 + r32 * 2; asm volatile("" : "+v"(lane_e));
+#pragma unroll
+    for (int r = 0; r < 16; ++r) { const int ro = ((r & 3) + 8 * (r >> 2)) * 272;
+#pragma unroll
+      for (int d0 = 0; d0 < 4; ++d0) *(unsigned short*)(ep + lane_e + ro + d0 * 64) = (unsigned short)(cvtpk(o[d0][r] * rli[r], 0.f) & 0xffffu); }
+    asm volatile("s_waitcnt lgkmcnt(0)" ::: "memory");
+    int lane_q = lane; asm volatile("" : "+v"(lane_q));
+    const int row0 = lane_q >> 4, ch = lane_q & 15;
+    unsigned short* Yw = Ob + (long)(wid * QBLK + row0) * LDO + ch * 8; const unsigned short* Gw = Gb + (long)(wid * QBLK + row0) * LDO + ch * 8;
+#pragma unroll
+    for (int hf = 0; hf < 2; ++hf) { u32x4 gv[4], ov[4];
+#pragma unroll
+      for (int i = 0; i < 4; ++i) gv[i] = *(const u32x4*)(Gw + (long)(4 * (4 * hf + i)) * LDO);
+#pragma unroll
+      for (int i = 0; i < 4; ++i) ov[i] = *(const u32x4*)(ep + (row0 + 4 * (4 * hf + i)) * 272 + ch * 16);
+#pragma unroll
+      for (int i = 0; i < 4; ++i) { u32x4 w;
+#pragma unroll
+        for (int j = 0; j < 4; ++j) { const float lo = __uint_as_float(ov[i][j] << 16) * __uint_as_float(gv[i][j] << 16), hi2 = __uint_as_float(ov[i][j] & 0xffff0000u) * __uint_as_float(gv[i][j] & 0xffff0000u); w[j] = cvtpk(lo, hi2); }
+        *(u32x4*)(Yw + (long)(4 * (4 * hf + i)) * LDO) = w; }
+      asm volatile("" ::: "memory"); }
+  }
+  __syncthreads();
+#undef DMAK
+#undef DMAV
+#undef GLDS
+#undef RESC
+}
+
+}
+
+#ifndef ATT_DMA_A
+#define ATT_DMA_A 0
+#endif
+#ifndef ATT_DMA_B
+#define ATT_DMA_B 0
+#endif
+#ifndef ATT_PP
+#define ATT_PP 1
+#endif
+#if ATT_PP
+#define ATT_BODY attn_dense_body_pp
+#ifndef ATT_NQR_A
+#define ATT_NQR_A 8
+#endif
+#elif ATT_DMA_A
+#define ATT_BODY attn_dense_body_dma
+#ifndef ATT_NQR_A
+#define ATT_NQR_A 8
+#endif
+#else
+#define ATT_BODY attn_dense_body
+#endif
+#if ATT_DMA_B
+#define ATT_BODY_B attn_dense_body_dma
+#ifndef ATT_NQR_B
+#define ATT_NQR_B 11
+#endif
+#else
+#define ATT_BODY_B attn_dense_body
+#endif
 #ifndef ATT_NQR_A
 #define ATT_NQR_A 6
 #endif
@@ -788,15 +1204,23 @@
         int b, hd, q0, kb, seq;
         if (ii < 4) { const int i = (ii & 1) + 4 * (ii >> 1); const int p = i * 8 + x; b = p >> 5; hd = p & 31; q0 = b * SB + slot * 256; kb = b * SB; seq = SB; }
         else { if (F.bid >= 32) break; b = F.bid >> 4; hd = F.bid & 15; q0 = b * SB + S; kb = q0; seq = CTX; }
-        att::attn_dense_body<att::bf16, 3072, 3072, 4096, 128, 64, ATT_SD_A, ATT_NQR_A>(A1 + (size_t)q0 * 3072 + hd * 128, A1 + (size_t)kb * 3072 + 2048 + (hd >> 2) * 128, nullptr,
+        att::ATT_BODY<att::bf16, 3072, 3072, 4096, 128, 64, ATT_SD_A, ATT_NQR_A>(A1 + (size_t)q0 * 3072 + hd * 128, A1 + (size_t)kb * 3072 + 2048 + (hd >> 2) * 128, nullptr,
                             A1 + (size_t)kb * 3072 + 2560 + (hd >> 2) * 128, Y0 + (size_t)q0 * 4096 + hd * 128, G0 + (size_t)q0 * 4096 + hd * 128, seq, lds);
         __syncthreads();
     }
+#ifdef ATT_PRB
+    if (a.var & 4) for (int ii = 0; ii < 4; ++ii) {
+        const int i = (ii & 1) + 4 * (ii >> 1); const int p = i * 8 + x; const int b = p >> 5, hd = p & 31, q0 = b * SB + slot * 256, kb = b * SB;
+        att::attn_dense_body<att::bf16, 3072, 3072, 4096, 128, 64, ATT_SD_A, ATT_NQR_A, ATT_PRB>(A1 + (size_t)q0 * 3072 + hd * 128, A1 + (size_t)kb * 3072 + 2048 + (hd >> 2) * 128, nullptr,
+                            A1 + (size_t)kb * 3072 + 2560 + (hd >> 2) * 128, Y0 + (size_t)q0 * 4096 + hd * 128, G0 + (size_t)q0 * 4096 + hd * 128, SB, lds);
+        __syncthreads();
+    }
+#endif
     for (int ii = 0; ii < ((a.var & 2) ? 0 : 5); ++ii) {
         int b, h, q0, kb, seq;
         if (ii < 4) { const int i = 2 + (ii & 1) + 4 * (ii >> 1); const int p = i * 8 + x; b = p >> 5; h = (p & 31) - 16; q0 = b * SB + slot * 256; kb = b * SB; seq = SB; }
         else { if (F.bid >= 32) break; b = F.bid >> 4; h = F.bid & 15; q0 = b * SB + S; kb = q0; seq = CTX; }
-        att::attn_dense_body<att::bf16, 3072, 4096, 4096, 192, 64, ATT_SD_B, ATT_NQR_B>(QB + (size_t)q0 * 3072 + h * 192, KVB + (size_t)kb * 4096 + h * 256, KRb + (size_t)kb * 64,
+        att::ATT_BODY_B<att::bf16, 3072, 4096, 4096, 192, 64, ATT_SD_B, ATT_NQR_B>(QB + (size_t)q0 * 3072 + h * 192, KVB + (size_t)kb * 4096 + h * 256, KRb + (size_t)kb * 64,
                             KVB + (size_t)kb * 4096 + h * 256 + 128, Y0 + (size_t)q0 * 4096 + 2048 + h * 128, G0 + (size_t)q0 * 4096 + 2048 + h * 128, seq, lds);
         __syncthreads();
     }
@@ -986,6 +1410,29 @@
             f32x4 x0 = (f32x4){v[0], v[1], v[2], v[3]} * rs * o0, x1 = (f32x4){v[4], v[5], v[6], v[7]} * rs * o1; const u32x4 g = gg[h];
             x0[0] *= bf_lo(g.x); x0[1] *= bf_hi(g.x); x0[2] *= bf_lo(g.y); x0[3] *= bf_hi(g.y); x1[0] *= bf_lo(g.z); x1[1] *= bf_hi(g.z); x1[2] *= bf_lo(g.w); x1[3] *= bf_hi(g.w);
             *(u32x4*)(Y1 + row * 4096 + h * 512 + F.lane * 8) = pack8(x0, x1); }
+    }
+}
+__device__ __forceinline__ void final_norm_b_phase(const Frame& F, const bf16_t* src, float* out, const float* fg) {
+    const int base = F.bid * (NB * S / 256);
+    for (int i0 = F.wave; i0 < NB * S / 256; i0 += 16) {
+        const int rot = (F.bid * 5) & 63;
+        const size_t ra = (size_t)(base + ((i0 + rot) & 63)) * D, rb = (size_t)(base + ((i0 + 8 + rot) & 63)) * D;
+        const u32x2* xa = (const u32x2*)(src + ra) + F.lane; const u32x2* xb = (const u32x2*)(src + rb) + F.lane;
+        u32x2 wa[16], wb[16]; float sa = 0.f, sb = 0.f;
+#pragma unroll
+        for (int j = 0; j < 16; ++j) wa[j] = __builtin_nontemporal_load(xa + 64 * j);
+#pragma unroll
+        for (int j = 0; j < 16; ++j) wb[j] = __builtin_nontemporal_load(xb + 64 * j);
+#pragma unroll
+        for (int j = 0; j < 16; ++j) { const float a0 = bf_lo(wa[j].x), a1 = bf_hi(wa[j].x), a2 = bf_lo(wa[j].y), a3 = bf_hi(wa[j].y); sa += (a0 * a0 + a1 * a1) + (a2 * a2 + a3 * a3); }
+#pragma unroll
+        for (int j = 0; j < 16; ++j) { const float a0 = bf_lo(wb[j].x), a1 = bf_hi(wb[j].x), a2 = bf_lo(wb[j].y), a3 = bf_hi(wb[j].y); sb += (a0 * a0 + a1 * a1) + (a2 * a2 + a3 * a3); }
+        const float rsa = 1.0f / sqrtf(wave_sum(sa) * (1.f / D) + EPS), rsb = 1.0f / sqrtf(wave_sum(sb) * (1.f / D) + EPS);
+        f32x4* oa = (f32x4*)(out + ra) + F.lane; f32x4* ob = (f32x4*)(out + rb) + F.lane;
+#pragma unroll
+        for (int j = 0; j < 16; ++j) { const f32x4 gg = *(const f32x4*)(fg + 4 * (F.lane + 64 * j));
+            const f32x4 va = {bf_lo(wa[j].x), bf_hi(wa[j].x), bf_lo(wa[j].y), bf_hi(wa[j].y)}, vb = {bf_lo(wb[j].x), bf_hi(wb[j].x), bf_lo(wb[j].y), bf_hi(wb[j].y)};
+            __builtin_nontemporal_store(va * rsa * gg, oa + 64 * j); __builtin_nontemporal_store(vb * rsb * gg, ob + 64 * j); }
     }
 }
 __device__ __forceinline__ void final_norm_phase(const Frame& F, float* out, const float* fg) {
@@ -1195,6 +1642,12 @@
 }
 namespace fk {
 constexpr int NPHASE = 14;
+#ifndef BF_TAIL
+#define BF_TAIL 0
+#endif
+#ifndef STAGGER
+#define STAGGER 0
+#endif
 __global__ void __launch_bounds__(NTHR, 2) fwd(Args args) {
     extern __shared__ __attribute__((aligned(16))) unsigned char lds_raw[];
     Frame F; F.lds = (LAS unsigned char*)lds_raw; F.tid = threadIdx.x; F.lane = F.tid & 63; F.wave = __builtin_amdgcn_readfirstlane(F.tid >> 6); F.G = gridDim.x; F.bid = blockIdx.x;
@@ -1221,15 +1674,17 @@
         Gemm g{(const bf16_t*)(ws + WS_H), (const bf16_t*)(ws + WS_W1T), 4096, 4096, 4096}; Order S_; S_.init(NPANEL, 35, F.G, F.bid, 0);
         EpiL0 E{(bf16_t*)(ws + WS_A1), (bf16_t*)(ws + WS_CQKV), (bf16_t*)(ws + WS_G0), (bf16_t*)(ws + WS_KR), (float*)(ws + WS_SSQ), args.in[8], args.in[9],
                 (const float*)(ws + WS_ROPEA), (const float*)(ws + WS_ROPEB), XCH};
+        const bool early = STAGGER && F.bid >= 6 && ((F.bid >> 3) & 1);
+        if (early) { late_convert(F, args, 6 * NWAVES, (F.G - 6) * NWAVES, 0); __syncthreads(); }
         gemm_phase<EpiL0>(F.lds + LDS_STAGE, g, S_, E);
-        late_convert(F, args, 6 * NWAVES, (F.G - 6) * NWAVES, 0);
+        if (!early) late_convert(F, args, 6 * NWAVES, (F.G - 6) * NWAVES, 0);
     }
     SEAM(2);
     if (IN(3)) {
         { Gemm g{(const bf16_t*)(ws + WS_CQKV), (const bf16_t*)(ws + WS_WUQ), 1024, 1536, 1024}; Order S_; S_.init(NPANEL, 12, F.G, F.bid, 0);
           EpiUp<0> E{(bf16_t*)(ws + WS_QB), 3072, (const float*)(ws + WS_SSQ), (const float*)(ws + WS_ROPEB)};
           gemm_phase<EpiUp<0>>(F.lds + LDS_STAGE, g, S_, E); }
-        { Gemm g{(const bf16_t*)(ws + WS_CQKV) + 1024, (const bf16_t*)(ws + WS_WUKV), 512, 1536, 512}; Order S_; S_.init(NPANEL, 16, F.G, F.bid, 0);
+        { Gemm g{(const bf16_t*)(ws + WS_CQKV) + 1024, (const bf16_t*)(ws + WS_WUKV), 512, 1536, 512}; Order S_; S_.init(NPANEL, 16, F.G, (F.bid + 128) & 255, 0);
           EpiUp<1> E{(bf16_t*)(ws + WS_KVB), 4096, (const float*)(ws + WS_SSQ), (const float*)(ws + WS_ROPEB)};
           gemm_phase<EpiUp<1>>(F.lds + LDS_STAGE, g, S_, E); }
     }
@@ -1239,8 +1694,10 @@
     if (IN(5)) {
         Gemm g{(const bf16_t*)(ws + WS_Y0), (const bf16_t*)(ws + WS_WO), 4096, 4096, 4096}; Order S_; S_.init(NPANEL, 16, F.G, F.bid, 0);
         EpiRes E{args.in[0], args.in[2], mod, args.out, x1c};
+        const bool early = STAGGER && F.bid >= 32 && ((F.bid >> 3) & 1);
+        if (early) { late_convert(F, args, 32 * NWAVES, (F.G - 32) * NWAVES, 1); __syncthreads(); }
         gemm_phase<EpiRes>(F.lds + LDS_STAGE, g, S_, E);
-        late_convert(F, args, 32 * NWAVES, (F.G - 32) * NWAVES, 1);
+        if (!early) late_convert(F, args, 32 * NWAVES, (F.G - 32) * NWAVES, 1);
     }
     SEAM(5);
     const float* mod1 = mod + 3 * 12288;
@@ -1288,11 +1745,20 @@
     SEAM(11);
     if (IN(12)) {
         Gemm g{(const bf16_t*)(ws + WS_Y1), (const bf16_t*)(ws + WS_WO2), 4096, 4096, 4096}; Order S_; S_.init(64, 16, F.G, F.bid, 1);
+#if BF_TAIL
+        EpiResB E{args.out, mod1, (bf16_t*)(ws + WS_H)};
+        gemm_phase<EpiResB>(F.lds + LDS_STAGE, g, S_, E);
+#else
         EpiRes E{args.out, x1c, mod1, args.out, x1c};
         gemm_phase<EpiRes>(F.lds + LDS_STAGE, g, S_, E);
+#endif
     }
     SEAM(12);
+#if BF_TAIL
+    if (IN(13)) { final_norm_b_phase(F, (const bf16_t*)(ws + WS_H), args.out, args.in[22]); }
+#else
     if (IN(13)) { final_norm_phase(F, args.out, args.in[22]); }
+#endif
 #undef IN
 #undef SEAM
 }
```

Result: no change. 7.613 ms (-0.1%).
